# Kernel tuning notes

Hardware: AMD Instinct MI355X
Metric: run time of the kernel (lower is better)

Reference implementation:

```python
"""Hybrid flow-matching backbone: DEPTH layers over latent tokens with an un-noised context prefix.

Inputs : x (BATCH, SEQ, D_MODEL) latent tokens, c (BATCH, D_MODEL) conditioning vector,
         ctx (BATCH, CTX_LEN, D_MODEL) context tokens, c_ctx (D_MODEL,) constant context modulation,
         plus all per-layer parameters.
Output : (BATCH, SEQ, D_MODEL) latent stream after the final RMSNorm.
Even layers: Hyena order-2 long convolution (A) || chunked gMLP spatial gating (B).
Odd layers : bidirectional RG-LRU (C) || multi-scale pooling mixer (D).
Every layer: PEER product-key single-neuron expert channel mixer.
"""
import math
import jax
import jax.numpy as jnp
from jax import lax

D_MODEL = 2048
BATCH = 1
SEQ = 8192
DEPTH = 2

CTX_LEN = 256
N_EVEN = (DEPTH + 1) // 2
N_ODD = DEPTH // 2
RMS_EPS = 1e-6
N_MOD = 6

HY_WIDTH = D_MODEL // 2
HY_ORDER = 2
HY_CONV_W = 3
HY_EMB = 33
HY_BANDS = (HY_EMB - 1) // 2
HY_FFN = 64
HY_N_FILT = 2 * HY_ORDER * HY_WIDTH
HY_DECAY_TARGET = 1e-2
HY_FAST_PCT = 0.3
HY_SLOW_PCT = 1.5
GM_WIDTH = D_MODEL // 2
GM_CHUNK = 128
GM_HEADS = 8
GM_HEAD_DIM = GM_WIDTH // GM_HEADS
EVEN_PROJ = (HY_ORDER + 1) * HY_WIDTH + 2 * GM_WIDTH
LRU_WIDTH = D_MODEL // 2
LRU_HEADS = 8
LRU_HEAD_DIM = LRU_WIDTH // LRU_HEADS
LRU_CONV_W = 4
LRU_C = 8.0
POOL_WIDTH = D_MODEL // 2
POOL_WINDOWS = (2, 4, 8, 16)
POOL_GROUP = POOL_WIDTH // len(POOL_WINDOWS)
ODD_PROJ = 2 * LRU_WIDTH + POOL_WIDTH
PEER_HEADS = 8
PEER_NKEYS = 128
PEER_N = PEER_NKEYS * PEER_NKEYS
PEER_DKEY = 256
PEER_TOPK = 16
PEER_BLOCK = 128


def rmsnorm(x, g):
    x32 = x.astype(jnp.float32)
    y = x32 * lax.rsqrt(jnp.mean(x32 * x32, axis=-1, keepdims=True) + RMS_EPS)
    return y.astype(x.dtype) * g


def modulate(x, shift, scale):
    return x * (1 + scale) + shift


def dwconv_centred(x, w, b):
    '''Depthwise conv over positions with offsets -(W-1)//2 .. W//2, zero padded. x (B,L,C), w (W,C).'''
    width = w.shape[0]
    left = (width - 1) // 2
    L = x.shape[1]
    xp = jnp.pad(x, ((0, 0), (left, width - 1 - left), (0, 0)))
    y = b
    for k in range(width):
        y = y + w[k] * xp[:, k:k + L]
    return y


def hyena_filters(L, w1, b1, w2, b2, w3, freq, deltas):
    '''Implicit filters for a sequence of length L from positions 0..L-1 -> (L, 2 dirs, HY_ORDER, HY_WIDTH).'''
    t = jnp.arange(L, dtype=jnp.float32)
    t_norm = t / max(L - 1, 1)
    bands = jnp.linspace(1e-4, HY_BANDS - 1, HY_BANDS, dtype=jnp.float32)
    ang = (2.0 * math.pi / L) * t[:, None] * bands[None, :]
    feats = jnp.concatenate([t_norm[:, None], jnp.cos(ang), -jnp.sin(ang)], axis=-1)
    h = jnp.sin(freq * (feats @ w1 + b1))
    h = jnp.sin(freq * (h @ w2 + b2))
    h = (h @ w3) * jnp.exp(-t_norm[:, None] * jnp.abs(deltas))
    h = h.astype(jnp.float32).reshape(L, 2, HY_ORDER, HY_WIDTH)
    return h / jnp.sum(jnp.abs(h), axis=(0, 1), keepdims=True)


def long_conv_bidir(u, h_fwd, h_bwd):
    '''y[t] = sum_{s<=t} h_fwd[t-s] u[s] + sum_{s>t} h_bwd[s-t-1] u[s], via FFT of size 2L. u (B,L,C).'''
    L = u.shape[1]
    k = jnp.concatenate([h_fwd, h_bwd[::-1]], axis=0)
    U = jnp.fft.rfft(u.astype(jnp.float32), n=2 * L, axis=1)
    K = jnp.fft.rfft(k, n=2 * L, axis=0)
    y = jnp.fft.irfft(U * K[None], n=2 * L, axis=1)[:, :L]
    return y.astype(u.dtype)


def even_mixer(h, w_in, conv_w, conv_b, f_w1, f_b1, f_w2, f_b2, f_w3, f_freq, f_deltas, hy_bias,
               gm_norm, gm_ws, gm_bs, w_out):
    '''Hyena head groups || chunked gMLP head groups on one sequence h (B,L,D).'''
    B, L, _ = h.shape
    proj = h @ w_in
    za = dwconv_centred(proj[..., :(HY_ORDER + 1) * HY_WIDTH], conv_w, conv_b)
    parts = jnp.split(za, HY_ORDER + 1, axis=-1)
    filt = hyena_filters(L, f_w1, f_b1, f_w2, f_b2, f_w3, f_freq, f_deltas)
    z = parts[0]
    for n in range(HY_ORDER):
        z = parts[n + 1] * (long_conv_bidir(z, filt[:, 0, n], filt[:, 1, n]) + hy_bias[n] * z)
    u, vg = jnp.split(jax.nn.gelu(proj[..., (HY_ORDER + 1) * HY_WIDTH:]), 2, axis=-1)
    vg = rmsnorm(vg, gm_norm).reshape(B, L // GM_CHUNK, GM_CHUNK, GM_HEADS, GM_HEAD_DIM)
    s = jnp.einsum('hpq,bnqhc->bnphc', gm_ws, vg) + gm_bs.T[:, :, None]
    yb = u * s.reshape(B, L, GM_WIDTH)
    return jnp.concatenate([z, yb], axis=-1) @ w_out


def linear_scan(a, b, h0, reverse):
    '''h_t = a_t h_{t-1} + b_t (reverse: h_t = a_t h_{t+1} + b_t); h0 is the state before the first step.'''
    if reverse:
        b = b.at[:, -1].add(a[:, -1] * h0)
    else:
        b = b.at[:, 0].add(a[:, 0] * h0)

    def combine(e1, e2):
        a1, b1 = e1
        a2, b2 = e2
        return a1 * a2, a2 * b1 + b2

    _, hs = lax.associative_scan(combine, (a, b), reverse=reverse, axis=1)
    return hs


def rglru_direction(xr, w_a, b_a, w_x, b_x, lam, h0, reverse):
    B, L, _ = xr.shape
    x32 = xr.astype(jnp.float32)
    xh = x32.reshape(B, L, LRU_HEADS, LRU_HEAD_DIM)
    r = jax.nn.sigmoid(jnp.einsum('blhi,hij->blhj', xh, w_a).reshape(B, L, LRU_WIDTH) + b_a)
    i = jax.nn.sigmoid(jnp.einsum('blhi,hij->blhj', xh, w_x).reshape(B, L, LRU_WIDTH) + b_x)
    log_a = -LRU_C * r * jax.nn.softplus(-lam)
    a = jnp.exp(log_a)
    b = jnp.sqrt(-jnp.expm1(2.0 * log_a)) * (i * x32)
    return linear_scan(a, b, h0, reverse)


def multiscale_pool(xp, w, b, scale):
    '''Four channel groups: centred mean over windows 2/4/8/16 minus the token, per-group linear, per-channel scale.'''
    B, L, _ = xp.shape
    t = jnp.arange(L)
    outs = []
    for g, win in enumerate(POOL_WINDOWS):
        xg = xp[..., g * POOL_GROUP:(g + 1) * POOL_GROUP].astype(jnp.float32)
        cs = jnp.concatenate([jnp.zeros((B, 1, POOL_GROUP), jnp.float32), jnp.cumsum(xg, axis=1)], axis=1)
        lo = jnp.clip(t - win // 2, 0, L)
        hi = jnp.clip(t + win // 2, 0, L)
        mean = (cs[:, hi] - cs[:, lo]) / (hi - lo).astype(jnp.float32)[None, :, None]
        outs.append((mean - xg).astype(xp.dtype) @ w[g] + b[g])
    return jnp.concatenate(outs, axis=-1) * scale


def odd_mixer(h, init_f, init_b, w_in, conv_w, conv_b, lru_wa, lru_ba, lru_wx, lru_bx, lru_lam,
              pool_w, pool_b, pool_scale, w_out, with_output):
    '''RG-LRU head groups || pooling channel groups on one sequence; returns (output or None, final scan states).'''
    proj = h @ w_in
    xr = dwconv_centred(proj[..., LRU_WIDTH:2 * LRU_WIDTH], conv_w, conv_b)
    hf = rglru_direction(xr, lru_wa[0], lru_ba[0], lru_wx[0], lru_bx[0], lru_lam[0], init_f, False)
    hb = rglru_direction(xr, lru_wa[1], lru_ba[1], lru_wx[1], lru_bx[1], lru_lam[1], init_b, True)
    states = (hf[:, -1], hb[:, 0])
    if not with_output:
        return None, states
    yc = jax.nn.gelu(proj[..., :LRU_WIDTH]) * (hf + hb).astype(h.dtype)
    yd = multiscale_pool(proj[..., 2 * LRU_WIDTH:], pool_w, pool_b, pool_scale)
    return jnp.concatenate([yc, yd], axis=-1) @ w_out, states


def peer(h, q_w, sub_keys, u_tab, v_tab):
    '''Product-key retrieval of single-neuron experts. h (B,L,D) -> (B,L,D).'''
    B, L, D = h.shape
    T = B * L
    hf = h.reshape(T, D)
    q = (hf @ q_w).reshape(T, PEER_HEADS, 2, PEER_DKEY // 2).astype(jnp.float32)
    s = jnp.einsum('thsk,hsnk->thsn', q, sub_keys.astype(jnp.float32))
    s_top, i_top = lax.top_k(s, PEER_TOPK)
    cand = (s_top[:, :, 0, :, None] + s_top[:, :, 1, None, :]).reshape(T, PEER_HEADS, PEER_TOPK * PEER_TOPK)
    c_top, c_idx = lax.top_k(cand, PEER_TOPK)
    idx_a = jnp.take_along_axis(i_top[:, :, 0], c_idx // PEER_TOPK, axis=-1)
    idx_b = jnp.take_along_axis(i_top[:, :, 1], c_idx % PEER_TOPK, axis=-1)
    expert = idx_a * PEER_NKEYS + idx_b
    gate = jax.nn.softmax(c_top, axis=-1).astype(h.dtype)
    nb = T // PEER_BLOCK

    def block(args):
        xb, eb, gb = args
        act = jax.nn.gelu(jnp.einsum('td,thkd->thk', xb, u_tab[eb]))
        return jnp.einsum('thk,thkd->td', gb * act, v_tab[eb])

    out = lax.map(block, (hf.reshape(nb, PEER_BLOCK, D),
                          expert.reshape(nb, PEER_BLOCK, PEER_HEADS, PEER_TOPK),
                          gate.reshape(nb, PEER_BLOCK, PEER_HEADS, PEER_TOPK)))
    return out.reshape(B, L, D)


def setup_inputs(seed: int = 0) -> dict:
    key = jax.random.key(seed)
    ks = iter(jax.random.split(key, 64))
    D = D_MODEL

    def nrm(shape, scale):
        return scale * jax.random.normal(next(ks), shape, jnp.float32)

    min_decay = math.log(HY_DECAY_TARGET) / HY_SLOW_PCT
    max_decay = math.log(HY_DECAY_TARGET) / HY_FAST_PCT
    deltas = jnp.linspace(min_decay, max_decay, HY_N_FILT, dtype=jnp.float32)[None]
    hy_deltas = deltas * (1.0 + nrm((N_EVEN, HY_N_FILT), 0.05))
    a_pow = jax.random.uniform(next(ks), (N_ODD, 2, LRU_WIDTH), jnp.float32, 0.9, 0.999)
    s_lam = a_pow ** (1.0 / LRU_C)
    lru_lam = jnp.log(s_lam) - jnp.log1p(-s_lam)
    return {
        'x': nrm((BATCH, SEQ, D), 1.0),
        'c': nrm((BATCH, D), 1.0),
        'ctx': nrm((BATCH, CTX_LEN, D), 1.0),
        'c_ctx': nrm((D,), 1.0),
        'ada_w': nrm((DEPTH, D, N_MOD * D), 0.5 * D ** -0.5),
        'ada_b': nrm((DEPTH, N_MOD * D), 0.02),
        'norm_mix': 1.0 + nrm((DEPTH, D), 0.05),
        'norm_ffn': 1.0 + nrm((DEPTH, D), 0.05),
        'norm_final': 1.0 + nrm((D,), 0.05),
        'ev_w_in': nrm((N_EVEN, D, EVEN_PROJ), D ** -0.5),
        'ev_conv_w': nrm((N_EVEN, HY_CONV_W, (HY_ORDER + 1) * HY_WIDTH), HY_CONV_W ** -0.5),
        'ev_conv_b': nrm((N_EVEN, (HY_ORDER + 1) * HY_WIDTH), 0.02),
        'hy_w1': nrm((N_EVEN, HY_EMB, HY_FFN), HY_EMB ** -0.5),
        'hy_b1': nrm((N_EVEN, HY_FFN), 0.1),
        'hy_w2': nrm((N_EVEN, HY_FFN, HY_FFN), HY_FFN ** -0.5),
        'hy_b2': nrm((N_EVEN, HY_FFN), 0.1),
        'hy_w3': nrm((N_EVEN, HY_FFN, HY_N_FILT), HY_FFN ** -0.5),
        'hy_freq': 1.0 + nrm((N_EVEN, HY_FFN), 0.05),
        'hy_deltas': hy_deltas,
        'hy_bias': nrm((N_EVEN, HY_ORDER, HY_WIDTH), 0.5),
        'gm_norm': 1.0 + nrm((N_EVEN, GM_WIDTH), 0.05),
        'gm_ws': nrm((N_EVEN, GM_HEADS, GM_CHUNK, GM_CHUNK), GM_CHUNK ** -0.5),
        'gm_bs': 1.0 + nrm((N_EVEN, GM_HEADS, GM_CHUNK), 0.02),
        'ev_w_out': nrm((N_EVEN, D, D), D ** -0.5),
        'od_w_in': nrm((N_ODD, D, ODD_PROJ), D ** -0.5),
        'od_conv_w': nrm((N_ODD, LRU_CONV_W, LRU_WIDTH), LRU_CONV_W ** -0.5),
        'od_conv_b': nrm((N_ODD, LRU_WIDTH), 0.02),
        'lru_wa': nrm((N_ODD, 2, LRU_HEADS, LRU_HEAD_DIM, LRU_HEAD_DIM), LRU_HEAD_DIM ** -0.5),
        'lru_ba': nrm((N_ODD, 2, LRU_WIDTH), 0.02),
        'lru_wx': nrm((N_ODD, 2, LRU_HEADS, LRU_HEAD_DIM, LRU_HEAD_DIM), LRU_HEAD_DIM ** -0.5),
        'lru_bx': nrm((N_ODD, 2, LRU_WIDTH), 0.02),
        'lru_lam': lru_lam,
        'pool_w': nrm((N_ODD, len(POOL_WINDOWS), POOL_GROUP, POOL_GROUP), POOL_GROUP ** -0.5),
        'pool_b': nrm((N_ODD, len(POOL_WINDOWS), POOL_GROUP), 0.02),
        'pool_scale': 1.0 + nrm((N_ODD, POOL_WIDTH), 0.05),
        'od_w_out': nrm((N_ODD, D, D), D ** -0.5),
        'peer_q': nrm((DEPTH, D, PEER_HEADS * PEER_DKEY), D ** -0.5),
        'peer_keys': nrm((DEPTH, PEER_HEADS, 2, PEER_NKEYS, PEER_DKEY // 2), (PEER_DKEY // 2) ** -0.5),
        'peer_u': nrm((DEPTH, PEER_N, D), D ** -0.5),
        'peer_v': nrm((DEPTH, PEER_N, D), PEER_HEADS ** -0.5),
    }


def reference(x, c, ctx, c_ctx, ada_w, ada_b, norm_mix, norm_ffn, norm_final,
              ev_w_in, ev_conv_w, ev_conv_b, hy_w1, hy_b1, hy_w2, hy_b2, hy_w3, hy_freq, hy_deltas, hy_bias,
              gm_norm, gm_ws, gm_bs, ev_w_out,
              od_w_in, od_conv_w, od_conv_b, lru_wa, lru_ba, lru_wx, lru_bx, lru_lam,
              pool_w, pool_b, pool_scale, od_w_out,
              peer_q, peer_keys, peer_u, peer_v):
    xc = ctx
    for l in range(DEPTH):
        last = l == DEPTH - 1
        sh1, sc1, g1, sh2, sc2, g2 = jnp.split((jax.nn.silu(c) @ ada_w[l] + ada_b[l])[:, None, :], N_MOD, axis=-1)
        csh1, csc1, cg1, csh2, csc2, cg2 = jnp.split(jax.nn.silu(c_ctx) @ ada_w[l] + ada_b[l], N_MOD, axis=-1)
        hx = modulate(rmsnorm(x, norm_mix[l]), sh1, sc1)
        if l % 2 == 0:
            e = l // 2
            ev_args = (ev_w_in[e], ev_conv_w[e], ev_conv_b[e], hy_w1[e], hy_b1[e], hy_w2[e], hy_b2[e], hy_w3[e],
                       hy_freq[e], hy_deltas[e], hy_bias[e], gm_norm[e], gm_ws[e], gm_bs[e], ev_w_out[e])
            x = x + g1 * even_mixer(hx, *ev_args)
            if not last:
                hc = modulate(rmsnorm(xc, norm_mix[l]), csh1, csc1)
                xc = xc + cg1 * even_mixer(hc, *ev_args)
        else:
            o = l // 2
            od_args = (od_w_in[o], od_conv_w[o], od_conv_b[o], lru_wa[o], lru_ba[o], lru_wx[o], lru_bx[o],
                       lru_lam[o], pool_w[o], pool_b[o], pool_scale[o], od_w_out[o])
            hc = modulate(rmsnorm(xc, norm_mix[l]), csh1, csc1)
            zero_state = jnp.zeros((hc.shape[0], LRU_WIDTH), jnp.float32)
            yc, (st_f, st_b) = odd_mixer(hc, zero_state, zero_state, *od_args, with_output=not last)
            y, _ = odd_mixer(hx, st_f, st_b, *od_args, with_output=True)
            x = x + g1 * y
            if not last:
                xc = xc + cg1 * yc
        x = x + g2 * peer(modulate(rmsnorm(x, norm_ffn[l]), sh2, sc2), peer_q[l], peer_keys[l], peer_u[l], peer_v[l])
        if not last:
            xc = xc + cg2 * peer(modulate(rmsnorm(xc, norm_ffn[l]), csh2, csc2),
                                 peer_q[l], peer_keys[l], peer_u[l], peer_v[l])
    return rmsnorm(x, norm_final)
```

## Files before the change

kernel.hip:

```cpp
#include <hip/hip_runtime.h>
#include <hip/hip_cooperative_groups.h>
#include <stdint.h>
#include <cstdio>
namespace cg = cooperative_groups;

#ifndef ONE_LAUNCH
#define ONE_LAUNCH 1
#endif

typedef unsigned short bf16_t;
using bf16x8 = __attribute__((ext_vector_type(8))) short;
using f32x4 = __attribute__((ext_vector_type(4))) float;
using u32x4 = __attribute__((ext_vector_type(4))) unsigned int;
using u32x2 = __attribute__((ext_vector_type(2))) unsigned int;
__device__ __forceinline__ u32x4 mk4(unsigned a, unsigned b, unsigned c, unsigned d) { u32x4 r; r.x = a; r.y = b; r.z = c; r.w = d; return r; }
__device__ __forceinline__ u32x2 mk2(unsigned a, unsigned b) { u32x2 r; r.x = a; r.y = b; return r; }

#define TS 8448
#define TX 8192
#define DM 2048
#define NPH 19
#ifndef ONLY_PH
#define ONLY_PH -1
#endif
#define PHON(k) (ONLY_PH < 0 || ONLY_PH == (k))
#ifndef REP_P0
#define REP_P0 1
#endif
#ifndef REP_GEMM
#define REP_GEMM 1
#endif
#ifndef REP_P3
#define REP_P3 1
#endif
#ifndef REP_P18
#define REP_P18 1
#endif
#ifndef REP_TOPK
#define REP_TOPK 1
#endif
#ifndef REP_L1S
#define REP_L1S 1
#endif

struct P {
  const float *x, *c, *ctx, *cctx, *ada_w, *ada_b, *norm_mix, *norm_ffn, *norm_final;
  const float *ev_w_in, *ev_conv_w, *ev_conv_b, *hy_w1, *hy_b1, *hy_w2, *hy_b2, *hy_w3, *hy_freq, *hy_deltas, *hy_bias;
  const float *gm_norm, *gm_ws, *gm_bs, *ev_w_out;
  const float *od_w_in, *od_conv_w, *od_conv_b, *lru_wa, *lru_ba, *lru_wx, *lru_bx, *lru_lam, *pool_w, *pool_b, *pool_scale, *od_w_out;
  const float *peer_q, *peer_keys, *peer_u, *peer_v;
  float* out;
  float* MOD;
  bf16_t* H2B;
  bf16_t* W3T;
  bf16_t* WT_EVIN;
  bf16_t* WT_EVOUT;
  bf16_t* WT_ODIN;
  bf16_t* WT_ODOUT;
  bf16_t* WT_PQ;
  bf16_t* WG;
  bf16_t* KEYB;
  bf16_t* GMWS;
  bf16_t* WTPOOL;
  unsigned char* UB;
  unsigned char* VB;
  float* SU;
  float* SV;
  bf16_t* ABUF0;
  bf16_t* ABUF1;
  float* PROJT;
  float* PROJ1;
  float* XR;
  bf16_t* XRB;
  bf16_t* PD;
  bf16_t* FILT;
  float* Z1;
  float* ABA;
  float* ABB;
  float* XA;
  bf16_t* QB;
  float* SC;
  float2* AGG;
  unsigned* BAR;
};

__device__ __forceinline__ bf16_t f2bf(float f) {
  uint32_t u = __float_as_uint(f);
  u += 0x7FFFu + ((u >> 16) & 1u);
  return (bf16_t)(u >> 16);
}
__device__ __forceinline__ float bf2f(bf16_t b) { return __uint_as_float(((uint32_t)b) << 16); }
__device__ __forceinline__ uint32_t pack2(float a, float b) { return (uint32_t)f2bf(a) | ((uint32_t)f2bf(b) << 16); }
__device__ __forceinline__ float bflo(uint32_t u) { return __uint_as_float(u << 16); }
__device__ __forceinline__ float bfhi(uint32_t u) { return __uint_as_float(u & 0xFFFF0000u); }
__device__ __forceinline__ float gelu_f(float x) {
  float u = 0.7978845608028654f * (x + 0.044715f * x * x * x);
  return x / (1.f + __expf(-2.f * u));
}
__device__ __forceinline__ float sigmoid_f(float x) { return 1.f / (1.f + __expf(-x)); }
__device__ __forceinline__ float wave_sum(float v) {
#pragma unroll
  for (int o = 32; o >= 1; o >>= 1) v += __shfl_xor(v, o);
  return v;
}
__device__ __forceinline__ uint32_t wave_max_u32(uint32_t v) {
#pragma unroll
  for (int o = 32; o >= 1; o >>= 1) { uint32_t t = (uint32_t)__shfl_xor((int)v, o); v = v > t ? v : t; }
  return v;
}
__device__ __forceinline__ uint32_t fkey(float f) { uint32_t u = __float_as_uint(f); return (u & 0x80000000u) ? ~u : (u | 0x80000000u); }
__device__ __forceinline__ float funkey(uint32_t k) { uint32_t u = (k & 0x80000000u) ? (k & 0x7FFFFFFFu) : ~k; return __uint_as_float(u); }

#define LDS_S 72
template <int NI>
__device__ __forceinline__ void gemm_core_t(f32x4 (&acc)[4][NI], const bf16_t* __restrict__ A, int lda,
                                            const bf16_t* __restrict__ Bt, int ldb, int K, bf16_t* sA, bf16_t* sB) {
  const int tid = threadIdx.x, lane = tid & 63, wid = tid >> 6, wr = wid >> 1, wc = wid & 1;
  const int lr = tid >> 3, lc = (tid & 7) * 8;
#pragma unroll
  for (int i = 0; i < 4; ++i)
#pragma unroll
    for (int j = 0; j < NI; ++j) acc[i][j] = (f32x4){0.f, 0.f, 0.f, 0.f};
  u32x4 ra[4], rb[NI];
#pragma unroll
  for (int i = 0; i < 4; ++i) ra[i] = *(const u32x4*)(A + (size_t)(lr + 32 * i) * lda + lc);
#pragma unroll
  for (int i = 0; i < NI; ++i) rb[i] = *(const u32x4*)(Bt + (size_t)(lr + 32 * i) * ldb + lc);
  const int nk = K >> 6;
  for (int kt = 0; kt < nk; ++kt) {
    __syncthreads();
#pragma unroll
    for (int i = 0; i < 4; ++i) *(u32x4*)(sA + (lr + 32 * i) * LDS_S + lc) = ra[i];
#pragma unroll
    for (int i = 0; i < NI; ++i) *(u32x4*)(sB + (lr + 32 * i) * LDS_S + lc) = rb[i];
    __syncthreads();
    if (kt + 1 < nk) {
      const int ko = (kt + 1) * 64;
#pragma unroll
      for (int i = 0; i < 4; ++i) ra[i] = *(const u32x4*)(A + (size_t)(lr + 32 * i) * lda + ko + lc);
#pragma unroll
      for (int i = 0; i < NI; ++i) rb[i] = *(const u32x4*)(Bt + (size_t)(lr + 32 * i) * ldb + ko + lc);
    }
    bf16x8 af[2][4], bfr[2][NI];
#pragma unroll
    for (int ks = 0; ks < 2; ++ks) {
#pragma unroll
      for (int mi = 0; mi < 4; ++mi)
        af[ks][mi] = *(const bf16x8*)(sA + (wr * 64 + mi * 16 + (lane & 15)) * LDS_S + ks * 32 + (lane >> 4) * 8);
#pragma unroll
      for (int ni = 0; ni < NI; ++ni)
        bfr[ks][ni] = *(const bf16x8*)(sB + (wc * 16 * NI + ni * 16 + (lane & 15)) * LDS_S + ks * 32 + (lane >> 4) * 8);
    }
#pragma unroll
    for (int ks = 0; ks < 2; ++ks)
#pragma unroll
      for (int mi = 0; mi < 4; ++mi)
#pragma unroll
        for (int ni = 0; ni < NI; ++ni)
          acc[mi][ni] = __builtin_amdgcn_mfma_f32_16x16x32_bf16(af[ks][mi], bfr[ks][ni], acc[mi][ni], 0, 0, 0);
  }
}
__device__ __forceinline__ void gemm_core(f32x4 (&acc)[4][4], const bf16_t* __restrict__ A, int lda,
                                          const bf16_t* __restrict__ Bt, int ldb, int K, bf16_t* sA, bf16_t* sB) {
  gemm_core_t<4>(acc, A, lda, Bt, ldb, K, sA, sB);
}

template <class Epi>
__device__ __forceinline__ void gemm_phase(const bf16_t* A, int lda, const bf16_t* Bt, int ldb, int M, int N, int K,
                                           char* smem, int bid, int nb, Epi epi) {
  const int numM = M >> 7, numN = N >> 7;
  bf16_t* sA = (bf16_t*)smem;
  bf16_t* sB = sA + 128 * LDS_S;
  const int lane = threadIdx.x & 63, wid = threadIdx.x >> 6, wr = wid >> 1, wc = wid & 1;
  const int total = numM * numN;
  const int full = (total / nb) * nb;
  const int vb = ((nb & 7) == 0) ? (bid & 7) * (nb >> 3) + (bid >> 3) : bid;
  auto tile_of = [&](int id, int& mt, int& nt) {
    const int gsz = 8 * numN, g = id / gsz, fm = g * 8;
    const int rows = (numM - fm) < 8 ? (numM - fm) : 8;
    const int r = id - g * gsz;
    mt = fm + r % rows; nt = r / rows;
  };
  for (int id = vb; id < full; id += nb) {
    int mt, nt;
    tile_of(id, mt, nt);
    f32x4 acc[4][4];
    gemm_core_t<4>(acc, A + (size_t)mt * 128 * lda, lda, Bt + (size_t)nt * 128 * ldb, ldb, K, sA, sB);
#pragma unroll
    for (int mi = 0; mi < 4; ++mi)
#pragma unroll
      for (int ni = 0; ni < 4; ++ni)
        epi(mt * 128 + wr * 64 + mi * 16 + (lane >> 4) * 4, nt * 128 + wc * 64 + ni * 16 + (lane & 15), acc[mi][ni]);
  }
  for (int u = vb; u < (total - full) * 4; u += nb) {
    const int id = full + (u >> 2), qd = u & 3;
    int mt, nt;
    tile_of(id, mt, nt);
    f32x4 acc[4][1];
    gemm_core_t<1>(acc, A + (size_t)mt * 128 * lda, lda, Bt + (size_t)(nt * 128 + qd * 32) * ldb, ldb, K, sA, sB);
#pragma unroll
    for (int mi = 0; mi < 4; ++mi)
      epi(mt * 128 + wr * 64 + mi * 16 + (lane >> 4) * 4, nt * 128 + qd * 32 + wc * 16 + (lane & 15), acc[mi][0]);
  }
}

__device__ __forceinline__ void ph_ada(const P& p, char* smem, int bid, int nb, int layer) {
  float* sc = (float*)smem;
  float* sx = sc + 2048;
  float* red = sx + 2048;
  const int tid = threadIdx.x;
  bool loaded = false;
  for (int item0 = bid; item0 < 384; item0 += nb) {
    const int item = item0 + layer * 384;
    if (!loaded) {
      for (int i = tid; i < 2048; i += 256) {
        float v = p.c[i]; sc[i] = v * sigmoid_f(v);
        float w = p.cctx[i]; sx[i] = w * sigmoid_f(w);
      }
      __syncthreads();
      loaded = true;
    }
    const int l = item / 384, cgp = item % 384;
    const int col = cgp * 32 + (tid & 31), kg = tid >> 5;
    const float* w = p.ada_w + (size_t)l * 2048 * 12288 + col;
    float a0 = 0.f, a1 = 0.f;
#pragma unroll 16
    for (int k = kg; k < 2048; k += 8) {
      float wv = w[(size_t)k * 12288];
      a0 += sc[k] * wv; a1 += sx[k] * wv;
    }
    red[(kg * 32 + (tid & 31)) * 2 + 0] = a0;
    red[(kg * 32 + (tid & 31)) * 2 + 1] = a1;
    __syncthreads();
    if (tid < 64) {
      const int cc = tid & 31, which = tid >> 5;
      float s = 0.f;
#pragma unroll
      for (int g = 0; g < 8; ++g) s += red[(g * 32 + cc) * 2 + which];
      const int colo = cgp * 32 + cc;
      p.MOD[(size_t)(l * 2 + which) * 12288 + colo] = s + p.ada_b[l * 12288 + colo];
    }
    __syncthreads();
  }
  __syncthreads();
}

__device__ __forceinline__ void ph_h2(const P& p, char* smem, int bid, int nb) {
  float* feats = (float*)smem;
  float* h1 = feats + 160;
  float* w1s = feats + 512;
  float* w2s = w1s + 33 * 64;
  const int tid = threadIdx.x, r = tid >> 6, j = tid & 63;
  if (bid < 2112) {
    for (int i = tid; i < 33 * 64; i += 256) w1s[i] = p.hy_w1[i];
    for (int i = tid; i < 64 * 64; i += 256) w2s[i] = p.hy_w2[i];
  }
  const float b1 = p.hy_b1[j], b2 = p.hy_b2[j], fr = p.hy_freq[j];
  __syncthreads();
  for (int item = bid; item < 2112; item += nb) {
    const int row = item * 4 + r;
    const int L = row < TX ? TX : 256;
    const int t = row < TX ? row : row - TX;
    if (j < 33) {
      const float tn = (float)t / (float)(L - 1);
      float f;
      if (j == 0) f = tn;
      else {
        const int bi = (j - 1) & 15;
        const float band = 1e-4f + (float)bi * ((15.f - 1e-4f) / 15.f);
        const float ang = (6.283185307179586f / (float)L) * (float)t * band;
        f = (j <= 16) ? cosf(ang) : -sinf(ang);
      }
      feats[r * 36 + j] = f;
    }
    __syncthreads();
    float a = b1;
#pragma unroll
    for (int i = 0; i < 33; ++i) a += feats[r * 36 + i] * w1s[i * 64 + j];
    h1[r * 64 + j] = sinf(fr * a);
    __syncthreads();
    float a2 = b2;
#pragma unroll 16
    for (int i = 0; i < 64; ++i) a2 += h1[r * 64 + i] * w2s[i * 64 + j];
    p.H2B[(size_t)row * 64 + j] = f2bf(sinf(fr * a2));
  }
  __syncthreads();
}

using f32x2 = __attribute__((ext_vector_type(2))) float;
#ifndef FP6_ORDER
#define FP6_ORDER 1
#endif
using v16f = __attribute__((ext_vector_type(16))) float;
using v32f = __attribute__((ext_vector_type(32))) float;
using v6u = __attribute__((ext_vector_type(6))) unsigned int;
#define ROWB 1536
__device__ __forceinline__ void ph_tables(const P& p, int bid, int nb) {
  const int lane = threadIdx.x & 63, w = threadIdx.x >> 6;
  for (int r = bid * 4 + w; r < 65536; r += nb * 4) {
    const int tb = r >> 15, row = r & 32767;
    const float* src = (tb ? p.peer_v : p.peer_u) + (size_t)row * 2048 + lane * 32;
    unsigned char* dst = (tb ? p.VB : p.UB) + (size_t)row * ROWB;
    f32x4 v[8];
    float amax = 0.f;
#pragma unroll
    for (int q = 0; q < 8; ++q) {
      v[q] = *(const f32x4*)(src + q * 4);
      amax = fmaxf(amax, fmaxf(fmaxf(fabsf(v[q].x), fabsf(v[q].y)), fmaxf(fabsf(v[q].z), fabsf(v[q].w))));
    }
#pragma unroll
    for (int o = 32; o >= 1; o >>= 1) amax = fmaxf(amax, __shfl_xor(amax, o));
    const float sc = (amax > 0.f) ? exp2f(floorf(log2f(7.5f / amax))) : 1.f;
    v16f a, b;
#pragma unroll
    for (int k = 0; k < 16; ++k) {
#if FP6_ORDER == 0
      const int ia = k, ib = 16 + k;
#else
      const int ia = 2 * k, ib = 2 * k + 1;
#endif
      a[k] = v[ia >> 2][ia & 3] * sc;
      b[k] = v[ib >> 2][ib & 3] * sc;
    }
    const v6u pk = __builtin_amdgcn_cvt_scalef32_2xpk16_fp6_f32(a, b, 1.0f);
#pragma unroll
    for (int jc = 0; jc < 3; ++jc) *(u32x2*)(dst + jc * 512 + lane * 8) = mk2(pk[2 * jc], pk[2 * jc + 1]);
    if (lane == 0) (tb ? p.SV : p.SU)[row] = 1.f / sc;
  }
}

__device__ __forceinline__ void transpose_job(const float* src, bf16_t* dst, int K, int N, int batch, char* smem, int bid, int nb) {
  float* s = (float*)smem;
  const int tid = threadIdx.x;
  const int tK = K >> 6, tN = N >> 6, per = tK * tN, total = batch * per;
  for (int item = bid; item < total; item += nb) {
    const int b = item / per, rem = item % per, tk = rem / tN, tn = rem % tN;
    const float* sp = src + (size_t)b * K * N + (size_t)(tk * 64) * N + tn * 64;
#pragma unroll
    for (int i = 0; i < 4; ++i) {
      const int row = (tid >> 4) + 16 * i, c4 = (tid & 15) * 4;
      float4 v = *(const float4*)(sp + (size_t)row * N + c4);
      s[row * 65 + c4 + 0] = v.x; s[row * 65 + c4 + 1] = v.y; s[row * 65 + c4 + 2] = v.z; s[row * 65 + c4 + 3] = v.w;
    }
    __syncthreads();
    const int n = tid >> 2, kq = tid & 3;
    uint32_t w[8];
#pragma unroll
    for (int e = 0; e < 8; ++e) w[e] = pack2(s[(kq * 16 + 2 * e) * 65 + n], s[(kq * 16 + 2 * e + 1) * 65 + n]);
    bf16_t* d = dst + (size_t)b * N * K + (size_t)(tn * 64 + n) * K + tk * 64 + kq * 16;
    *(u32x4*)d = mk4(w[0], w[1], w[2], w[3]);
    *(u32x4*)(d + 8) = mk4(w[4], w[5], w[6], w[7]);
    __syncthreads();
  }
}

__device__ __forceinline__ void ph_small_convert(const P& p, int bid, int nb) {
  const int gt = bid * 256 + threadIdx.x, gs = nb * 256;
  for (int i = gt; i < 2 * 16 * 128 * 128; i += gs) {
    const int k = i & 127, n = (i >> 7) & 127, hh = (i >> 14) & 15, dir = i >> 18;
    const int wc = n >> 6, ni = (n >> 4) & 3, l = n & 15;
    const int type = ni & 1, cl = (wc * 2 + (ni >> 1)) * 16 + l;
    const int h = hh >> 1, half = hh & 1, j = half * 64 + cl;
    const float* src = type ? p.lru_wx : p.lru_wa;
    p.WG[i] = f2bf(src[((size_t)(dir * 8 + h) * 128 + k) * 128 + j]);
  }
  for (int i = gt; i < 2 * 16 * 128 * 128; i += gs) p.KEYB[i] = f2bf(p.peer_keys[i]);
  for (int i = gt; i < 8 * 128 * 128; i += gs) p.GMWS[i] = f2bf(p.gm_ws[i]);
}

__device__ __forceinline__ void ph_norm(const float* srcx, const float* srcc, int nrows, const float* gnorm, const float* modx,
                        const float* modc, int shIdx, int scIdx, bf16_t* dst, int bid, int nb) {
  const int lane = threadIdx.x & 63, w = threadIdx.x >> 6;
  for (int row = bid * 4 + w; row < nrows; row += nb * 4) {
    const float* s = row < TX ? srcx + (size_t)row * DM : srcc + (size_t)(row - TX) * DM;
    const float* md = row < TX ? modx : modc;
    float4 v[8];
    float ss = 0.f;
#pragma unroll
    for (int i = 0; i < 8; ++i) {
      v[i] = ((const float4*)s)[i * 64 + lane];
      ss += v[i].x * v[i].x + v[i].y * v[i].y + v[i].z * v[i].z + v[i].w * v[i].w;
    }
    ss = wave_sum(ss);
    const float rstd = rsqrtf(ss * (1.f / DM) + 1e-6f);
#pragma unroll
    for (int i = 0; i < 8; ++i) {
      const int d = (i * 64 + lane) * 4;
      const float4 g = *(const float4*)(gnorm + d);
      const float4 sc = *(const float4*)(md + scIdx * DM + d);
      const float4 sh = *(const float4*)(md + shIdx * DM + d);
      const float y0 = v[i].x * rstd * g.x * (1.f + sc.x) + sh.x;
      const float y1 = v[i].y * rstd * g.y * (1.f + sc.y) + sh.y;
      const float y2 = v[i].z * rstd * g.z * (1.f + sc.z) + sh.z;
      const float y3 = v[i].w * rstd * g.w * (1.f + sc.w) + sh.w;
      *(u32x2*)(dst + (size_t)row * DM + d) = mk2(pack2(y0, y1), pack2(y2, y3));
    }
  }
}

__device__ __forceinline__ float conv3_at(const P& p, int part, int ch, int toff, int L, int s) {
  const int c = part * 1024 + ch;
  const float* row = p.PROJT + (size_t)c * TS + toff;
  float v = p.ev_conv_b[c] + p.ev_conv_w[3072 + c] * row[s];
  if (s > 0) v += p.ev_conv_w[c] * row[s - 1];
  if (s < L - 1) v += p.ev_conv_w[2 * 3072 + c] * row[s + 1];
  return v;
}

__device__ __forceinline__ float4 conv3_vec4(const P& p, int part, int ch, int toff, int L, int s0) {
  const int c = part * 1024 + ch;
  const float* row = p.PROJT + (size_t)c * TS + toff;
  const float4 m = *(const float4*)(row + s0);
  const float l = (s0 > 0) ? row[s0 - 1] : 0.f;
  const float r = (s0 + 4 < L) ? row[s0 + 4] : 0.f;
  const float b = p.ev_conv_b[c], w0 = p.ev_conv_w[c], w1 = p.ev_conv_w[3072 + c], w2 = p.ev_conv_w[2 * 3072 + c];
  float4 o;
  o.x = b + w0 * l + w1 * m.x + w2 * m.y;
  o.y = b + w0 * m.x + w1 * m.y + w2 * m.z;
  o.z = b + w0 * m.y + w1 * m.z + w2 * m.w;
  o.w = b + w0 * m.z + w1 * m.w + w2 * r;
  return o;
}

#define C3_LOAD(M, Lf, Rt, part, s0) { const float* row_ = p.PROJT + (size_t)((part) * 1024 + ch) * TS + toff; \
    M = *(const f32x4*)(row_ + (s0)); Lf = ((s0) > 0) ? row_[(s0) - 1] : 0.f; Rt = ((s0) + 4 < L) ? row_[(s0) + 4] : 0.f; }
__device__ __forceinline__ f32x4 c3_eval(f32x4 m, float l, float r, float b, float w0, float w1, float w2) {
  f32x4 o;
  o.x = b + w0 * l + w1 * m.x + w2 * m.y;
  o.y = b + w0 * m.x + w1 * m.y + w2 * m.z;
  o.z = b + w0 * m.y + w1 * m.z + w2 * m.w;
  o.w = b + w0 * m.z + w1 * m.w + w2 * r;
  return o;
}

template <int SEQ>
__device__ __forceinline__ void hyena_item(const P& p, char* smem, int ch) {
  constexpr int L = SEQ ? 256 : TX;
  constexpr int toff = SEQ ? TX : 0;
  constexpr int nB = L >> 7;
  constexpr int NT = SEQ ? 1 : 4;
  bf16_t* KK = (bf16_t*)smem;
  float* ybuf = (float*)smem;
  bf16_t* UP = (bf16_t*)(smem + 34816);
  bf16_t* CP = (bf16_t*)(smem + 51712);
  float* red = (float*)(smem + 59904);
  const int tid = threadIdx.x, lane = tid & 63, w = tid >> 6;
  for (int n = 0; n < 2; ++n) {
    const bf16_t* ff = p.FILT + (size_t)(n * 1024 + ch) * TS + toff;
    const bf16_t* fb = p.FILT + (size_t)(2048 + n * 1024 + ch) * TS + toff;
    float sabs = 0.f;
    {
      constexpr int NKK = ((2 * L) / 8 + 255) / 256;
      u32x4 kv[NKK];
#pragma unroll
      for (int k = 0; k < NKK; ++k) {
        const int idx = (tid + 256 * k) * 8;
        kv[k] = mk4(0u, 0u, 0u, 0u);
        if (idx < 2 * L) kv[k] = (idx >= L) ? *(const u32x4*)(ff + (idx - L)) : *(const u32x4*)(fb + (L - 8 - idx));
      }
#pragma unroll
      for (int k = 0; k < NKK; ++k) {
        const int idx = (tid + 256 * k) * 8;
        if (idx < 2 * L) {
          u32x4 v = kv[k];
          if (idx < L) {
            const u32x4 r = v;
            v.x = (r.w >> 16) | (r.w << 16); v.y = (r.z >> 16) | (r.z << 16); v.z = (r.y >> 16) | (r.y << 16); v.w = (r.x >> 16) | (r.x << 16);
          }
          sabs += fabsf(bflo(v.x)) + fabsf(bfhi(v.x)) + fabsf(bflo(v.y)) + fabsf(bfhi(v.y)) + fabsf(bflo(v.z)) + fabsf(bfhi(v.z)) + fabsf(bflo(v.w)) + fabsf(bfhi(v.w));
          *(u32x4*)(KK + (idx >> 7) * 136 + (idx & 127)) = v;
        }
      }
    }
    sabs = wave_sum(sabs);
    if (lane == 0) red[w] = sabs;
    const float cb0 = p.ev_conv_b[ch], cw00 = p.ev_conv_w[ch], cw01 = p.ev_conv_w[3072 + ch], cw02 = p.ev_conv_w[2 * 3072 + ch];
    {
      constexpr int NUP = ((L + 256) / 4 + 255) / 256;
      if (n == 0) {
        constexpr int CH = SEQ ? 1 : 3;
#pragma unroll 1
        for (int k0 = 0; k0 < NUP; k0 += CH) {
          f32x4 cm[CH]; float cl[CH], cr[CH];
#pragma unroll
          for (int k = 0; k < CH; ++k) {
            const int s0 = (tid + 256 * (k0 + k)) * 4 - 128;
            cm[k] = (f32x4){0.f, 0.f, 0.f, 0.f}; cl[k] = 0.f; cr[k] = 0.f;
            if (s0 >= 0 && s0 < L) C3_LOAD(cm[k], cl[k], cr[k], 0, s0)
          }
#pragma unroll
          for (int k = 0; k < CH; ++k) {
            const int iv = tid + 256 * (k0 + k), s0 = iv * 4 - 128;
            if (iv < (L + 256) / 4) {
              f32x4 u = (f32x4){0.f, 0.f, 0.f, 0.f};
              if (s0 >= 0 && s0 < L) u = c3_eval(cm[k], cl[k], cr[k], cb0, cw00, cw01, cw02);
              *(u32x2*)(UP + iv * 4) = mk2(pack2(u.x, u.y), pack2(u.z, u.w));
            }
          }
        }
      } else {
        f32x4 zv[NUP];
#pragma unroll
        for (int k = 0; k < NUP; ++k) {
          const int s0 = (tid + 256 * k) * 4 - 128;
          zv[k] = (f32x4){0.f, 0.f, 0.f, 0.f};
          if (s0 >= 0 && s0 < L) zv[k] = *(const f32x4*)(p.Z1 + (size_t)ch * TS + toff + s0);
        }
#pragma unroll
        for (int k = 0; k < NUP; ++k) {
          const int iv = tid + 256 * k;
          if (iv < (L + 256) / 4) *(u32x2*)(UP + iv * 4) = mk2(pack2(zv[k].x, zv[k].y), pack2(zv[k].z, zv[k].w));
        }
      }
    }
    __syncthreads();
    const float invS = 1.f / (red[0] + red[1] + red[2] + red[3]);

    f32x4 acc[2][NT];
#pragma unroll
    for (int a = 0; a < 2; ++a)
#pragma unroll
      for (int b = 0; b < NT; ++b) acc[a][b] = (f32x4){0.f, 0.f, 0.f, 0.f};

    auto build_window = [&](int c, int buf) {
      const int sg = tid >> 5, y0 = (tid & 31) * 8;
      uint32_t wv[4] = {0u, 0u, 0u, 0u};
      if (y0 < 248) {
        const int base = (c + 1) * 128 - 1 - y0 - sg + 128;
#pragma unroll
        for (int e = 0; e < 4; ++e) wv[e] = (uint32_t)UP[base - 2 * e] | ((uint32_t)UP[base - 2 * e - 1] << 16);
      }
      *(u32x4*)(CP + buf * 2048 + sg * 256 + y0) = mk4(wv[0], wv[1], wv[2], wv[3]);
    };
    build_window(0, 0);
    __syncthreads();
    for (int c = 0; c <= nB; ++c) {
      const int buf = c & 1;
      if (c < nB) build_window(c + 1, buf ^ 1);
      const bf16_t* cp = CP + buf * 2048;
      bf16x8 aF[2][2], bF[2][NT];
      const bf16_t* kbase[NT];
#pragma unroll
      for (int nt = 0; nt < NT; ++nt) {
        int e = nt * 16 + (lane & 15);
        if (e > nB - 1) e = nB - 1;
        kbase[nt] = KK + (e - c + nB) * 136 + 8 * (lane >> 4);
      }
      const bf16_t* abase = cp + 120 + 8 * (lane >> 4) - 8 * (lane & 15);
#pragma unroll
      for (int mi = 0; mi < 2; ++mi) aF[0][mi] = *(const bf16x8*)(abase + (7 - (2 * w + mi)) * 256);
#pragma unroll
      for (int nt = 0; nt < NT; ++nt) bF[0][nt] = *(const bf16x8*)(kbase[nt]);
#pragma unroll
      for (int js = 0; js < 4; ++js) {
        if (js < 3) {
#pragma unroll
          for (int mi = 0; mi < 2; ++mi) aF[(js + 1) & 1][mi] = *(const bf16x8*)(abase + (7 - (2 * w + mi)) * 256 + 32 * (js + 1));
#pragma unroll
          for (int nt = 0; nt < NT; ++nt) bF[(js + 1) & 1][nt] = *(const bf16x8*)(kbase[nt] + 32 * (js + 1));
        }
#pragma unroll
        for (int nt = 0; nt < NT; ++nt)
#pragma unroll
          for (int mi = 0; mi < 2; ++mi)
            acc[mi][nt] = __builtin_amdgcn_mfma_f32_16x16x32_bf16(aF[js & 1][mi], bF[js & 1][nt], acc[mi][nt], 0, 0, 0);
      }
      __syncthreads();
    }
#pragma unroll
    for (int mi = 0; mi < 2; ++mi)
#pragma unroll
      for (int nt = 0; nt < NT; ++nt) {
        const int e = nt * 16 + (lane & 15);
        if (e < nB) {
#pragma unroll
          for (int j = 0; j < 4; ++j) {
            const int rho = (lane >> 4) * 4 + j;
            const int tau = (2 * w + mi) + 8 * rho;
            ybuf[e * 128 + tau] = acc[mi][nt][j] * invS;
          }
        }
      }
    __syncthreads();
    const float bias = p.hy_bias[n * 1024 + ch];
    {
      constexpr int NE = (L / 4 + 255) / 256;
      const int pa = (n == 0) ? 1 : 2;
      const float pb = p.ev_conv_b[pa * 1024 + ch], pw0 = p.ev_conv_w[pa * 1024 + ch], pw1 = p.ev_conv_w[3072 + pa * 1024 + ch], pw2 = p.ev_conv_w[2 * 3072 + pa * 1024 + ch];
      constexpr int CE = SEQ ? 1 : 4;
#pragma unroll 1
      for (int k0 = 0; k0 < NE; k0 += CE) {
        f32x4 am[CE], bm[CE];
        float al[CE], ar[CE], bl[CE], br[CE];
#pragma unroll
        for (int k = 0; k < CE; ++k) {
          const int t0 = (tid + 256 * (k0 + k)) * 4;
          am[k] = (f32x4){0.f, 0.f, 0.f, 0.f}; bm[k] = am[k]; al[k] = 0.f; ar[k] = 0.f; bl[k] = 0.f; br[k] = 0.f;
          if (t0 < L) {
            C3_LOAD(am[k], al[k], ar[k], pa, t0)
            if (n == 0) C3_LOAD(bm[k], bl[k], br[k], 0, t0)
            else bm[k] = *(const f32x4*)(p.Z1 + (size_t)ch * TS + toff + t0);
          }
        }
#pragma unroll
        for (int k = 0; k < CE; ++k) {
          const int t0 = (tid + 256 * (k0 + k)) * 4;
          if (t0 < L) {
            const f32x4 y = *(const f32x4*)(ybuf + t0);
            const f32x4 xm = c3_eval(am[k], al[k], ar[k], pb, pw0, pw1, pw2);
            if (n == 0) {
              const f32x4 v = c3_eval(bm[k], bl[k], br[k], cb0, cw00, cw01, cw02);
              f32x4 z;
              z.x = xm.x * (y.x + bias * v.x); z.y = xm.y * (y.y + bias * v.y); z.z = xm.z * (y.z + bias * v.z); z.w = xm.w * (y.w + bias * v.w);
              *(f32x4*)(p.Z1 + (size_t)ch * TS + toff + t0) = z;
            } else {
              const f32x4 z1 = bm[k];
              bf16_t* o = p.ABUF1 + (size_t)(toff + t0) * DM + ch;
              o[0] = f2bf(xm.x * (y.x + bias * z1.x));
              o[DM] = f2bf(xm.y * (y.y + bias * z1.y));
              o[2 * DM] = f2bf(xm.z * (y.z + bias * z1.z));
              o[3 * DM] = f2bf(xm.w * (y.w + bias * z1.w));
            }
          }
        }
      }
    }
    __threadfence_block();
    __syncthreads();
  }
}

__device__ __forceinline__ void gmlp_item(const P& p, char* smem, int n, int h) {
  bf16_t* Bt = (bf16_t*)smem;
  float* rs = (float*)(smem + 34816);
  const int tid = threadIdx.x, lane = tid & 63, w = tid >> 6;
  const float* VG = p.PROJT + (size_t)4096 * TS + n * 128;
  {
    const int c8 = tid >> 5, q4 = (tid & 31) * 4;
    float4 s4 = make_float4(0.f, 0.f, 0.f, 0.f);
#pragma unroll 16
    for (int c = c8; c < 1024; c += 8) {
      const float4 v = *(const float4*)(VG + (size_t)c * TS + q4);
      s4.x += v.x * v.x; s4.y += v.y * v.y; s4.z += v.z * v.z; s4.w += v.w * v.w;
    }
    float* rs8 = rs + 128;
    *(float4*)(rs8 + c8 * 128 + q4) = s4;
  }
  __syncthreads();
  if (tid < 128) {
    float a = 0.f;
#pragma unroll
    for (int g = 0; g < 8; ++g) a += rs[128 + g * 128 + tid];
    rs[tid] = rsqrtf(a * (1.f / 1024.f) + 1e-6f);
  }
  __syncthreads();
  {
    const int c = tid >> 1, q0 = (tid & 1) * 64;
    const float g = p.gm_norm[h * 128 + c];
    const float* src = VG + (size_t)(h * 128 + c) * TS + q0;
#pragma unroll 4
    for (int i = 0; i < 16; ++i) {
      const float4 v = *(const float4*)(src + 4 * i);
      const int q = q0 + 4 * i;
      *(u32x2*)(Bt + c * 136 + q) = mk2(pack2(v.x * rs[q] * g, v.y * rs[q + 1] * g), pack2(v.z * rs[q + 2] * g, v.w * rs[q + 3] * g));
    }
  }
  __syncthreads();
  f32x4 acc[2][8];
#pragma unroll
  for (int a = 0; a < 2; ++a)
#pragma unroll
    for (int b = 0; b < 8; ++b) acc[a][b] = (f32x4){0.f, 0.f, 0.f, 0.f};
  const bf16_t* Aw = p.GMWS + (size_t)h * 128 * 128;
  bf16x8 afA[4][2];
#pragma unroll
  for (int ks = 0; ks < 4; ++ks)
#pragma unroll
    for (int mi = 0; mi < 2; ++mi)
      afA[ks][mi] = *(const bf16x8*)(Aw + (32 * w + 16 * mi + (lane & 15)) * 128 + ks * 32 + (lane >> 4) * 8);
#pragma unroll
  for (int ks = 0; ks < 4; ++ks) {
    bf16x8 bB[8];
#pragma unroll
    for (int ni = 0; ni < 8; ++ni) bB[ni] = *(const bf16x8*)(Bt + (ni * 16 + (lane & 15)) * 136 + ks * 32 + (lane >> 4) * 8);
#pragma unroll
    for (int ni = 0; ni < 8; ++ni)
#pragma unroll
      for (int mi = 0; mi < 2; ++mi)
        acc[mi][ni] = __builtin_amdgcn_mfma_f32_16x16x32_bf16(afA[ks][mi], bB[ni], acc[mi][ni], 0, 0, 0);
  }
#pragma unroll
  for (int mi = 0; mi < 2; ++mi)
#pragma unroll
    for (int ni = 0; ni < 8; ++ni) {
      const int c = ni * 16 + (lane & 15);
      const int p0 = 32 * w + 16 * mi + (lane >> 4) * 4;
      const float4 u = *(const float4*)(p.PROJT + (size_t)(3072 + h * 128 + c) * TS + n * 128 + p0);
      const float uu[4] = {u.x, u.y, u.z, u.w};
#pragma unroll
      for (int j = 0; j < 4; ++j) {
        const int pp = p0 + j;
        const float s = acc[mi][ni][j] + p.gm_bs[h * 128 + pp];
        p.ABUF1[(size_t)(n * 128 + pp) * DM + 1024 + h * 128 + c] = f2bf(uu[j] * s);
      }
    }
  __syncthreads();
}

#define BF8(dst, o, q) dst[o + 0] = bflo(q.x); dst[o + 1] = bfhi(q.x); dst[o + 2] = bflo(q.y); dst[o + 3] = bfhi(q.y); \
                       dst[o + 4] = bflo(q.z); dst[o + 5] = bfhi(q.z); dst[o + 6] = bflo(q.w); dst[o + 7] = bfhi(q.w);
template <int LAST>
__device__ __forceinline__ void ph_peer(const P& p, int layer, int ntok, char* smem, int bid, int nb) {
  const int tid = threadIdx.x, lane = tid & 63, w = tid >> 6;
  int* sExp = (int*)smem + w * 32;
  float* sGate = (float*)(smem + 512) + w * 32;
  uint32_t* LL = (uint32_t*)(smem + 1024) + w * 128;
  float* sPart = (float*)(smem + 4096);
  float* sRed = (float*)(smem + 4096 + 32768);
  const unsigned char* UBl = p.UB + (size_t)layer * 16384 * ROWB;
  const unsigned char* VBl = p.VB + (size_t)layer * 16384 * ROWB;
  const float* SUl = p.SU + layer * 16384;
  const float* SVl = p.SV + layer * 16384;
  const bf16_t* HP = LAST ? p.ABUF1 : p.ABUF0;
  float scv[8];
  if (bid < ntok) {
    const float* sp = p.SC + (size_t)bid * DM + w * 512 + lane;
#pragma unroll
    for (int k = 0; k < 8; ++k) scv[k] = sp[k * 64];
  }
  for (int t = bid; t < ntok; t += nb) {
    for (int rep_ = 0; rep_ < REP_TOPK; ++rep_) {
      uint32_t key[4][2], prefix[4];
      int need[4];
#pragma unroll
      for (int g = 0; g < 4; ++g) {
        key[g][0] = (((fkey(scv[g * 2 + 0]) + 0x2000u) >> 14) << 7) | (uint32_t)lane;
        key[g][1] = (((fkey(scv[g * 2 + 1]) + 0x2000u) >> 14) << 7) | (uint32_t)(lane + 64);
        prefix[g] = 0u; need[g] = 16;
      }
#pragma unroll 4
      for (int bit = 24; bit >= 0; --bit) {
        const uint32_t mh = ~((1u << bit) - 1u);
#pragma unroll
        for (int g = 0; g < 4; ++g) {
          const uint32_t cand = prefix[g] | (1u << bit);
          const int c = __popcll(__ballot((key[g][0] & mh) == cand)) + __popcll(__ballot((key[g][1] & mh) == cand));
          const bool ge_ = c >= need[g];
          prefix[g] = ge_ ? cand : prefix[g];
          need[g] = ge_ ? need[g] : need[g] - c;
        }
      }
#pragma unroll
      for (int g = 0; g < 4; ++g) {
        const bool q0 = key[g][0] >= prefix[g], q1 = key[g][1] >= prefix[g];
        const unsigned long long b0 = __ballot(q0), b1 = __ballot(q1);
        const int r0 = __builtin_amdgcn_mbcnt_hi((unsigned)(b0 >> 32), __builtin_amdgcn_mbcnt_lo((unsigned)b0, 0u));
        const int r1 = __popcll(b0) + __builtin_amdgcn_mbcnt_hi((unsigned)(b1 >> 32), __builtin_amdgcn_mbcnt_lo((unsigned)b1, 0u));
        uint32_t* Ls = LL + (g >> 1) * 48 + (g & 1) * 16;
        if (q0) Ls[r0 & 15] = key[g][0];
        if (q1) Ls[r1 & 15] = key[g][1];
      }
      const int ci_ = lane >> 2, jb = (lane & 3) * 4;
      uint32_t pk[2][4], cpre[2];
      int cneed[2];
#pragma unroll
      for (int hh = 0; hh < 2; ++hh) {
        const float s0 = funkey((LL[hh * 48 + ci_] >> 7) << 14);
#pragma unroll
        for (int jj = 0; jj < 4; ++jj) {
          const float s1 = funkey((LL[hh * 48 + 16 + jb + jj] >> 7) << 14);
          pk[hh][jj] = (((fkey(s0 + s1) + 0x2000u) >> 14) << 8) | (uint32_t)(ci_ * 16 + jb + jj);
        }
        cpre[hh] = 0u; cneed[hh] = 16;
      }
#pragma unroll 4
      for (int bit = 25; bit >= 0; --bit) {
        const uint32_t mh = ~((1u << bit) - 1u);
#pragma unroll
        for (int hh = 0; hh < 2; ++hh) {
          const uint32_t cand = cpre[hh] | (1u << bit);
          const int c = __popcll(__ballot((pk[hh][0] & mh) == cand)) + __popcll(__ballot((pk[hh][1] & mh) == cand)) +
                        __popcll(__ballot((pk[hh][2] & mh) == cand)) + __popcll(__ballot((pk[hh][3] & mh) == cand));
          const bool ge_ = c >= cneed[hh];
          cpre[hh] = ge_ ? cand : cpre[hh];
          cneed[hh] = ge_ ? cneed[hh] : cneed[hh] - c;
        }
      }
#pragma unroll
      for (int hh = 0; hh < 2; ++hh) {
        uint32_t* L0 = LL + hh * 48;
        uint32_t* L1 = L0 + 16;
        uint32_t* L2 = L0 + 32;
        int basec = 0;
#pragma unroll
        for (int jj = 0; jj < 4; ++jj) {
          const bool q = pk[hh][jj] >= cpre[hh];
          const unsigned long long bq = __ballot(q);
          const int r = basec + __builtin_amdgcn_mbcnt_hi((unsigned)(bq >> 32), __builtin_amdgcn_mbcnt_lo((unsigned)bq, 0u));
          if (q) L2[r & 15] = pk[hh][jj];
          basec += __popcll(bq);
        }
        const uint32_t mine = L2[lane & 15];
        const int cidx = (int)(mine & 255u);
        const float cv = funkey((mine >> 8) << 14);
        const int ia = (int)(L0[(cidx >> 4) & 15] & 127u);
        const int ib = (int)(L1[cidx & 15] & 127u);
        float mx = cv;
#pragma unroll
        for (int o = 8; o >= 1; o >>= 1) mx = fmaxf(mx, __shfl_xor(mx, o));
        const float ev = __expf(cv - mx);
        float sum = ev;
#pragma unroll
        for (int o = 8; o >= 1; o >>= 1) sum += __shfl_xor(sum, o);
        if (lane < 16) {
          sExp[hh * 16 + lane] = ia * 128 + ib;
          sGate[hh * 16 + lane] = ev / sum;
        }
      }
    }
    if (t + nb < ntok) {
      const float* sp = p.SC + (size_t)(t + nb) * DM + w * 512 + lane;
#pragma unroll
      for (int k = 0; k < 8; ++k) scv[k] = sp[k * 64];
    }
    u32x4 xq[4];
    {
      const u32x4* xr = (const u32x4*)(HP + (size_t)t * DM) + lane * 4;
#pragma unroll
      for (int q = 0; q < 4; ++q) xq[q] = xr[q];
    }
    float acc[32];
#pragma unroll
    for (int i = 0; i < 32; ++i) acc[i] = 0.f;
    u32x2 ub[2][3], vb[2][3];
    int ex[2], exn[2];
#pragma unroll
    for (int e = 0; e < 2; ++e) {
      exn[e] = __builtin_amdgcn_readfirstlane(sExp[e]);
      const u32x2* ur = (const u32x2*)(UBl + (size_t)exn[e] * ROWB) + lane;
#pragma unroll
      for (int jc = 0; jc < 3; ++jc) ub[e][jc] = ur[jc * 64];
    }
#pragma unroll 1
    for (int eb = 0; eb < 32; eb += 2) {
      float d[2];
#pragma unroll
      for (int e = 0; e < 2; ++e) {
        ex[e] = exn[e];
        v6u pk;
        pk[0] = ub[e][0].x; pk[1] = ub[e][0].y; pk[2] = ub[e][1].x; pk[3] = ub[e][1].y; pk[4] = ub[e][2].x; pk[5] = ub[e][2].y;
        const v32f uu = __builtin_amdgcn_cvt_scalef32_pk32_f32_fp6(pk, 1.0f);
        float sdot = 0.f;
#pragma unroll
        for (int q = 0; q < 4; ++q) {
          sdot += bflo(xq[q].x) * uu[q * 8 + 0] + bfhi(xq[q].x) * uu[q * 8 + 1] + bflo(xq[q].y) * uu[q * 8 + 2] + bfhi(xq[q].y) * uu[q * 8 + 3] +
                  bflo(xq[q].z) * uu[q * 8 + 4] + bfhi(xq[q].z) * uu[q * 8 + 5] + bflo(xq[q].w) * uu[q * 8 + 6] + bfhi(xq[q].w) * uu[q * 8 + 7];
        }
        d[e] = sdot;
        __builtin_amdgcn_sched_barrier(0);
      }
#pragma unroll
      for (int e = 0; e < 2; ++e) {
        const u32x2* vr = (const u32x2*)(VBl + (size_t)ex[e] * ROWB) + lane;
#pragma unroll
        for (int jc = 0; jc < 3; ++jc) vb[e][jc] = vr[jc * 64];
      }
      if (eb + 2 < 32) {
#pragma unroll
        for (int e = 0; e < 2; ++e) {
          exn[e] = __builtin_amdgcn_readfirstlane(sExp[eb + 2 + e]);
          const u32x2* ur = (const u32x2*)(UBl + (size_t)exn[e] * ROWB) + lane;
#pragma unroll
          for (int jc = 0; jc < 3; ++jc) ub[e][jc] = ur[jc * 64];
        }
      }
#pragma unroll
      for (int o = 32; o >= 1; o >>= 1) {
#pragma unroll
        for (int e = 0; e < 2; ++e) d[e] += __shfl_xor(d[e], o);
      }
#pragma unroll
      for (int e = 0; e < 2; ++e) {
        const float wg = sGate[eb + e] * gelu_f(d[e] * SUl[ex[e]]) * SVl[ex[e]];
        v6u pk;
        pk[0] = vb[e][0].x; pk[1] = vb[e][0].y; pk[2] = vb[e][1].x; pk[3] = vb[e][1].y; pk[4] = vb[e][2].x; pk[5] = vb[e][2].y;
        const v32f vv = __builtin_amdgcn_cvt_scalef32_pk32_f32_fp6(pk, 1.0f);
#pragma unroll
        for (int k = 0; k < 32; ++k) acc[k] += wg * vv[k];
        __builtin_amdgcn_sched_barrier(0);
      }
    }
    {
      float* dst = sPart + w * 2048 + lane * 32;
#pragma unroll
      for (int q = 0; q < 8; ++q) *(float4*)(dst + q * 4) = make_float4(acc[q * 4 + 0], acc[q * 4 + 1], acc[q * 4 + 2], acc[q * 4 + 3]);
    }
    __syncthreads();
    const int d0 = tid * 8;
    float r[8];
    {
      float4 a = *(const float4*)(sPart + d0), b = *(const float4*)(sPart + d0 + 4);
#pragma unroll
      for (int ww = 1; ww < 4; ++ww) {
        const float4 a2 = *(const float4*)(sPart + ww * 2048 + d0), b2 = *(const float4*)(sPart + ww * 2048 + d0 + 4);
        a.x += a2.x; a.y += a2.y; a.z += a2.z; a.w += a2.w; b.x += b2.x; b.y += b2.y; b.z += b2.z; b.w += b2.w;
      }
      r[0] = a.x; r[1] = a.y; r[2] = a.z; r[3] = a.w; r[4] = b.x; r[5] = b.y; r[6] = b.z; r[7] = b.w;
    }
    const int which = (t < TX) ? 0 : 1;
    const float* md = p.MOD + (size_t)(layer * 2 + which) * 12288;
    float* xrow = p.XA + (size_t)t * DM;
    float ss = 0.f;
#pragma unroll
    for (int hq = 0; hq < 2; ++hq) {
      const float4 xv = *(const float4*)(xrow + d0 + hq * 4);
      const float4 g2 = *(const float4*)(md + 5 * DM + d0 + hq * 4);
      float4 o;
      o.x = xv.x + g2.x * r[hq * 4 + 0]; o.y = xv.y + g2.y * r[hq * 4 + 1];
      o.z = xv.z + g2.z * r[hq * 4 + 2]; o.w = xv.w + g2.w * r[hq * 4 + 3];
      r[hq * 4 + 0] = o.x; r[hq * 4 + 1] = o.y; r[hq * 4 + 2] = o.z; r[hq * 4 + 3] = o.w;
      ss += o.x * o.x + o.y * o.y + o.z * o.z + o.w * o.w;
      if (!LAST) *(float4*)(xrow + d0 + hq * 4) = o;
    }
    ss = wave_sum(ss);
    if (lane == 0) sRed[w] = ss;
    __syncthreads();
    const float rstd = rsqrtf((sRed[0] + sRed[1] + sRed[2] + sRed[3]) * (1.f / DM) + 1e-6f);
    if (LAST) {
      float* orow = p.out + (size_t)t * DM;
#pragma unroll
      for (int hq = 0; hq < 2; ++hq) {
        const float4 g = *(const float4*)(p.norm_final + d0 + hq * 4);
        float4 o;
        o.x = r[hq * 4 + 0] * rstd * g.x; o.y = r[hq * 4 + 1] * rstd * g.y; o.z = r[hq * 4 + 2] * rstd * g.z; o.w = r[hq * 4 + 3] * rstd * g.w;
        *(float4*)(orow + d0 + hq * 4) = o;
      }
    } else {
      const float* md1 = p.MOD + (size_t)(2 + which) * 12288;
      const float* gn = p.norm_mix + DM;
      uint32_t o[4];
#pragma unroll
      for (int hq = 0; hq < 2; ++hq) {
        const float4 g = *(const float4*)(gn + d0 + hq * 4);
        const float4 sh = *(const float4*)(md1 + 0 * DM + d0 + hq * 4);
        const float4 sc = *(const float4*)(md1 + 1 * DM + d0 + hq * 4);
        const float y0 = r[hq * 4 + 0] * rstd * g.x * (1.f + sc.x) + sh.x;
        const float y1 = r[hq * 4 + 1] * rstd * g.y * (1.f + sc.y) + sh.y;
        const float y2 = r[hq * 4 + 2] * rstd * g.z * (1.f + sc.z) + sh.z;
        const float y3 = r[hq * 4 + 3] * rstd * g.w * (1.f + sc.w) + sh.w;
        o[hq * 2 + 0] = pack2(y0, y1); o[hq * 2 + 1] = pack2(y2, y3);
      }
      *(u32x4*)(p.ABUF1 + (size_t)t * DM + d0) = mk4(o[0], o[1], o[2], o[3]);
    }
    __syncthreads();
  }
}

__device__ __forceinline__ void ph_scores(const P& p, int ph, char* smem, int bid, int nb) {
  const int tid = threadIdx.x, lane = tid & 63, wid = tid >> 6, wr = wid >> 1, wc = wid & 1;
        const int layer = (ph == 7) ? 0 : 1;
        const int numM = (ph == 7) ? 66 : 64;
        bf16_t* sA = (bf16_t*)smem;
        bf16_t* sB = sA + 128 * LDS_S;
        for (int id = bid; id < numM * 16; id += nb) {
          const int mt = id % numM, hs = id / numM;
          f32x4 acc[4][4];
          gemm_core(acc, p.QB + (size_t)mt * 128 * DM + hs * 128, DM, p.KEYB + (size_t)(layer * 16 + hs) * 128 * 128, 128, 128, sA, sB);
#pragma unroll
          for (int mi = 0; mi < 4; ++mi)
#pragma unroll
            for (int ni = 0; ni < 4; ++ni)
#pragma unroll
              for (int j = 0; j < 4; ++j) {
                const int row = mt * 128 + wr * 64 + mi * 16 + (lane >> 4) * 4 + j;
                const int col = wc * 64 + ni * 16 + (lane & 15);
                p.SC[(size_t)row * DM + hs * 128 + col] = acc[mi][ni][j];
              }
        }
}

#define XB_TMO      128
#define XB_XCNT(j)  (256  + 64 * (j))
#define XB_XSUB(j)  (1280 + 64 * (j))
#define XB_XGEN(j)  (2304 + 64 * (j))
#define XB_TOP      3328
#define XB_TOPGEN   3392
#define XCD_BAR_WORDS 3456
#define XB_SPIN_CAP (1u << 22)
#define LAS __attribute__((address_space(3)))
__device__ __forceinline__ unsigned xb_ld(unsigned* p)              { return __hip_atomic_load(p, __ATOMIC_RELAXED, __HIP_MEMORY_SCOPE_AGENT); }
__device__ __forceinline__ unsigned xb_add(unsigned* p, unsigned v) { return __hip_atomic_fetch_add(p, v, __ATOMIC_RELAXED, __HIP_MEMORY_SCOPE_AGENT); }
__device__ __forceinline__ unsigned xb_xcc_id() { return (unsigned)__builtin_amdgcn_s_getreg((3 << 11) | 20) & 0xFu; }
#define XB_SPIN(cond, bar) do { unsigned _sp = 0; while (cond) { __builtin_amdgcn_s_sleep(1); \
    if ((++_sp & 255u) == 0u) { if (xb_ld(&(bar)[XB_TMO])) break; if (_sp > XB_SPIN_CAP) { atomicAdd(&(bar)[XB_TMO], 1u); break; } } } } while (0)
struct XcdBarrier { unsigned* bar; unsigned x; volatile LAS unsigned* st; };
__device__ __forceinline__ XcdBarrier xcd_barrier_post(unsigned* bar, volatile LAS unsigned* st) {
  XcdBarrier b; b.bar = bar; b.x = xb_xcc_id(); b.st = st;
  if (threadIdx.x == 0) (void)xb_add(&bar[XB_XCNT(b.x)], 1u);
  return b;
}
__device__ __forceinline__ void xcd_barrier_complete(unsigned* bar, unsigned x, unsigned& nloc, unsigned& nx, unsigned G) {
  unsigned sum, cnt, mine, sp = 0u;
  for (;;) {
    sum = 0u; cnt = 0u; mine = 0u;
#pragma unroll
    for (unsigned j = 0; j < 16; ++j) { const unsigned c = xb_ld(&bar[XB_XCNT(j)]); sum += c; cnt += (c > 0u) ? 1u : 0u; mine = (j == x) ? c : mine; }
    if (sum == G) break;
    __builtin_amdgcn_s_sleep(1);
    if ((++sp & 255u) == 0u) { if (xb_ld(&bar[XB_TMO])) break; if (sp > XB_SPIN_CAP) { atomicAdd(&bar[XB_TMO], 1u); break; } }
  }
  nloc = mine > 0u ? mine : 1u; nx = cnt > 0u ? cnt : 1u;
}
__device__ __forceinline__ void xcd_barrier_impl(unsigned* bar, unsigned x, volatile LAS unsigned* st, int tid_, unsigned G_) {
  asm volatile("s_waitcnt vmcnt(0)" ::: "memory");
  __syncthreads();
  if (tid_ == 0) {
    __builtin_amdgcn_s_waitcnt(0);
    const unsigned nloc = st[0], nx = st[1];
    const unsigned old = xb_add(&bar[XB_XSUB(x)], 1u);
    const unsigned gen = old / nloc;
    if (old + 1u == (gen + 1u) * nloc) {
      __builtin_amdgcn_fence(__ATOMIC_RELEASE, "agent");
      asm volatile("s_waitcnt vmcnt(0)" ::: "memory");
      const unsigned og = xb_add(&bar[XB_TOP], 1u);
      const unsigned tg = og / nx;
      if (og + 1u == (tg + 1u) * nx) xb_add(&bar[XB_TOPGEN], 1u);
      else XB_SPIN(xb_ld(&bar[XB_TOPGEN]) == tg, bar);
      __builtin_amdgcn_fence(__ATOMIC_ACQUIRE, "agent");
      xb_add(&bar[XB_XGEN(x)], 1u);
      asm volatile("s_waitcnt vmcnt(0)" ::: "memory");
    } else {
      XB_SPIN(xb_ld(&bar[XB_XGEN(x)]) == gen, bar);
      __builtin_amdgcn_fence(__ATOMIC_ACQUIRE, "agent");
      asm volatile("s_waitcnt vmcnt(0)" ::: "memory");
    }
  }
  __syncthreads();
}

template <bool COOP>
__global__ void __launch_bounds__(256, 2) mega(P p, int ph_lo, int ph_hi) {
  __shared__ __attribute__((aligned(16))) char smem[61424];
  const int bid = blockIdx.x, nb = gridDim.x;
  const int tid = threadIdx.x, lane = tid & 63, wid = tid >> 6;
  const int wr = wid >> 1, wc = wid & 1;
  (void)wr; (void)wc; (void)lane;
  if constexpr (COOP) { if (ph_hi < 0) cg::this_grid().sync(); }
  __shared__ uint4 xb_words;
  XcdBarrier xb;
  xb.bar = p.BAR; xb.x = 0u; xb.st = (volatile LAS unsigned*)&xb_words;
  if constexpr (COOP) {
    if (tid == 0) { xb.st[0] = 0u; xb.st[1] = 0u; }
    __syncthreads();
    xb = xcd_barrier_post(p.BAR, (volatile LAS unsigned*)&xb_words);
    if (tid == 0) {
      unsigned nloc = 1u, nx = 1u;
      xcd_barrier_complete(p.BAR, xb.x, nloc, nx, (unsigned)nb);
      xb.st[0] = nloc; xb.st[1] = nx;
    }
    __syncthreads();
  }
  {
    {
      if (PHON(0) && ph_lo <= 0 && 0 < ph_hi) { const int ph = 0; (void)ph;
        for (int rep_ = 0; rep_ < REP_P0; ++rep_) {
        ph_ada(p, smem, bid, nb, 0);
        ph_h2(p, smem, bid, nb);
        transpose_job(p.hy_w3, p.W3T, 64, 4096, 1, smem, bid, nb);
        transpose_job(p.ev_w_in, p.WT_EVIN, 2048, 5120, 1, smem, bid, nb);
        transpose_job(p.ev_w_out, p.WT_EVOUT, 2048, 2048, 1, smem, bid, nb);
        transpose_job(p.peer_q, p.WT_PQ, 2048, 2048, 1, smem, bid, nb);
        ph_small_convert(p, bid, nb);
        }
        if constexpr (COOP) if (ph + 1 < ph_hi) xcd_barrier_impl(xb.bar, xb.x, xb.st, tid, (unsigned)nb);
      }
      if (PHON(1) && ph_lo <= 1 && 1 < ph_hi) { const int ph = 1; (void)ph;
        for (int rep_ = 0; rep_ < REP_GEMM; ++rep_) {
        ph_norm(p.x, p.ctx, TS, p.norm_mix, p.MOD, p.MOD + 12288, 0, 1, p.ABUF0, bid, nb);
        gemm_phase(p.H2B, 64, p.W3T, 64, TS, 4096, 64, smem, bid, nb, [&](int row0, int col, f32x4 v) {
          const float ad = fabsf(p.hy_deltas[col]);
          float o[4];
#pragma unroll
          for (int j = 0; j < 4; ++j) {
            const int row = row0 + j;
            const float tn = row < TX ? (float)row * (1.f / 8191.f) : (float)(row - TX) * (1.f / 255.f);
            o[j] = v[j] * __expf(-tn * ad);
          }
          *(u32x2*)(p.FILT + (size_t)col * TS + row0) = mk2(pack2(o[0], o[1]), pack2(o[2], o[3]));
        });
        }
        if constexpr (COOP) if (ph + 1 < ph_hi) xcd_barrier_impl(xb.bar, xb.x, xb.st, tid, (unsigned)nb);
      }
      if (PHON(2) && ph_lo <= 2 && 2 < ph_hi) { const int ph = 2; (void)ph;
        for (int rep_ = 0; rep_ < REP_GEMM; ++rep_) {
        gemm_phase(p.ABUF0, DM, p.WT_EVIN, DM, TS, 5120, DM, smem, bid, nb, [&](int row0, int col, f32x4 v) {
          float4 o;
          if (col < 3072) { o.x = v[0]; o.y = v[1]; o.z = v[2]; o.w = v[3]; }
          else { o.x = gelu_f(v[0]); o.y = gelu_f(v[1]); o.z = gelu_f(v[2]); o.w = gelu_f(v[3]); }
          *(float4*)(p.PROJT + (size_t)col * TS + row0) = o;
        });
        }
        if constexpr (COOP) if (ph + 1 < ph_hi) xcd_barrier_impl(xb.bar, xb.x, xb.st, tid, (unsigned)nb);
      }
      if (PHON(3) && ph_lo <= 3 && 3 < ph_hi) { const int ph = 3; (void)ph;
        for (int rep_ = 0; rep_ < REP_P3; ++rep_) {
        const bool conv_first = ((bid / (nb >> 1)) & 1) != 0;
#define LATE_PREP() { ph_tables(p, bid, nb); __syncthreads(); ph_ada(p, smem, bid, nb, 1); \
          transpose_job(p.od_w_in, p.WT_ODIN, 2048, 3072, 1, smem, bid, nb); \
          transpose_job(p.od_w_out, p.WT_ODOUT, 2048, 2048, 1, smem, bid, nb); \
          transpose_job(p.peer_q + (size_t)DM * DM, p.WT_PQ + (size_t)DM * DM, 2048, 2048, 1, smem, bid, nb); \
          transpose_job(p.pool_w, p.WTPOOL, 256, 256, 4, smem, bid, nb); __syncthreads(); }
        if (conv_first) LATE_PREP()
        for (int item = bid; item < 2048 + 528; item += nb) {
          if (item < 1024) hyena_item<0>(p, smem, item);
          else if (item < 2048) hyena_item<1>(p, smem, item - 1024);
          else gmlp_item(p, smem, (item - 2048) >> 3, (item - 2048) & 7);
        }
        if (!conv_first) LATE_PREP()
        }
        if constexpr (COOP) if (ph + 1 < ph_hi) xcd_barrier_impl(xb.bar, xb.x, xb.st, tid, (unsigned)nb);
      }
      if (PHON(4) && ph_lo <= 4 && 4 < ph_hi) { const int ph = 4; (void)ph;
        for (int rep_ = 0; rep_ < REP_GEMM; ++rep_) {
        gemm_phase(p.ABUF1, DM, p.WT_EVOUT, DM, TS, DM, DM, smem, bid, nb, [&](int row0, int col, f32x4 v) {
#pragma unroll
          for (int j = 0; j < 4; ++j) {
            const int row = row0 + j;
            const float base = row < TX ? p.x[(size_t)row * DM + col] : p.ctx[(size_t)(row - TX) * DM + col];
            const float g = p.MOD[(size_t)(row < TX ? 0 : 1) * 12288 + 2 * DM + col];
            p.XA[(size_t)row * DM + col] = base + g * v[j];
          }
        });
        }
        if constexpr (COOP) if (ph + 1 < ph_hi) xcd_barrier_impl(xb.bar, xb.x, xb.st, tid, (unsigned)nb);
      }
      if (PHON(5) && ph_lo <= 5 && 5 < ph_hi) { const int ph = 5; (void)ph;
        ph_norm(p.XA, p.XA + (size_t)TX * DM, TS, p.norm_ffn, p.MOD, p.MOD + 12288, 3, 4, p.ABUF0, bid, nb);
        if constexpr (COOP) if (ph + 1 < ph_hi) xcd_barrier_impl(xb.bar, xb.x, xb.st, tid, (unsigned)nb);
      }
      if (PHON(6) && ph_lo <= 6 && 6 < ph_hi) { const int ph = 6; (void)ph;
        for (int rep_ = 0; rep_ < REP_GEMM; ++rep_) {
        gemm_phase(p.ABUF0, DM, p.WT_PQ, DM, TS, DM, DM, smem, bid, nb, [&](int row0, int col, f32x4 v) {
#pragma unroll
          for (int j = 0; j < 4; ++j) p.QB[(size_t)(row0 + j) * DM + col] = f2bf(v[j]);
        });
        }
        if constexpr (COOP) if (ph + 1 < ph_hi) xcd_barrier_impl(xb.bar, xb.x, xb.st, tid, (unsigned)nb);
      }
      if (PHON(7) && ph_lo <= 7 && 7 < ph_hi) { const int ph = 7; ph_scores(p, 7, smem, bid, nb);
        if constexpr (COOP) if (ph + 1 < ph_hi) xcd_barrier_impl(xb.bar, xb.x, xb.st, tid, (unsigned)nb);
      }
      if (PHON(8) && ph_lo <= 8 && 8 < ph_hi) { const int ph = 8; (void)ph;
        ph_peer<0>(p, 0, TS, smem, bid, nb);
        if constexpr (COOP) if (ph + 1 < ph_hi) xcd_barrier_impl(xb.bar, xb.x, xb.st, tid, (unsigned)nb);
      }
      if (PHON(9) && ph_lo <= 9 && 9 < ph_hi) { const int ph = 9; (void)ph;
        for (int rep_ = 0; rep_ < REP_GEMM; ++rep_) {
        gemm_phase(p.ABUF1, DM, p.WT_ODIN, DM, TS, 3072, DM, smem, bid, nb, [&](int row0, int col, f32x4 v) {
#pragma unroll
          for (int j = 0; j < 4; ++j) p.PROJ1[(size_t)(row0 + j) * 3072 + col] = (col < 1024) ? gelu_f(v[j]) : v[j];
        });
        }
        if constexpr (COOP) if (ph + 1 < ph_hi) xcd_barrier_impl(xb.bar, xb.x, xb.st, tid, (unsigned)nb);
      }
      if (PHON(10) && ph_lo <= 10 && 10 < ph_hi) { const int ph = 10; (void)ph;
        for (int rep_ = 0; rep_ < REP_L1S; ++rep_) {
        for (int idx = bid * 256 + tid; idx < TS * 256; idx += nb * 256) {
          const int t = idx >> 8, c4 = (idx & 255) * 4;
          const int lo = t < TX ? 0 : TX, hi = t < TX ? TX : TS;
          float4 a = *(const float4*)(p.od_conv_b + c4);
#pragma unroll
          for (int k = 0; k < 4; ++k) {
            const int tt = t + k - 1;
            if (tt >= lo && tt < hi) {
              const float4 xv = *(const float4*)(p.PROJ1 + (size_t)tt * 3072 + 1024 + c4);
              const float4 wv = *(const float4*)(p.od_conv_w + k * 1024 + c4);
              a.x += wv.x * xv.x; a.y += wv.y * xv.y; a.z += wv.z * xv.z; a.w += wv.w * xv.w;
            }
          }
          *(float4*)(p.XR + (size_t)t * 1024 + c4) = a;
          *(u32x2*)(p.XRB + (size_t)t * 1024 + c4) = mk2(pack2(a.x, a.y), pack2(a.z, a.w));
        }
        for (int idx = bid * 256 + tid; idx < TX * 256; idx += nb * 256) {
          const int t = idx >> 8, c4 = (idx & 255) * 4;
          const int half = 1 << (c4 >> 8);
          const int lo = (t - half) < 0 ? 0 : (t - half);
          const int hi = (t + half) > TX ? TX : (t + half);
          float4 s = make_float4(0.f, 0.f, 0.f, 0.f);
          for (int q = lo; q < hi; ++q) {
            const float4 xv = *(const float4*)(p.PROJ1 + (size_t)q * 3072 + 2048 + c4);
            s.x += xv.x; s.y += xv.y; s.z += xv.z; s.w += xv.w;
          }
          const float inv = 1.f / (float)(hi - lo);
          const float4 x0 = *(const float4*)(p.PROJ1 + (size_t)t * 3072 + 2048 + c4);
          *(u32x2*)(p.PD + (size_t)t * 1024 + c4) = mk2(pack2(s.x * inv - x0.x, s.y * inv - x0.y), pack2(s.z * inv - x0.z, s.w * inv - x0.w));
        }
        }
        if constexpr (COOP) if (ph + 1 < ph_hi) xcd_barrier_impl(xb.bar, xb.x, xb.st, tid, (unsigned)nb);
      }
      if (PHON(11) && ph_lo <= 11 && 11 < ph_hi) { const int ph = 11; (void)ph;
        for (int rep_ = 0; rep_ < REP_L1S; ++rep_) {
        bf16_t* sA = (bf16_t*)smem;
        bf16_t* sB = sA + 128 * LDS_S;
        for (int id = bid; id < 2112 + 512; id += nb) {
          f32x4 acc[4][4];
          if (id < 2112) {
            const int mt = id % 66, g = id / 66, dir = g >> 4, hh = g & 15, h = hh >> 1, half = hh & 1;
            gemm_core(acc, p.XRB + (size_t)mt * 128 * 1024 + h * 128, 1024, p.WG + (size_t)(dir * 16 + hh) * 128 * 128, 128, 128, sA, sB);
#pragma unroll
            for (int gq = 0; gq < 2; ++gq) {
              const int c = h * 128 + half * 64 + (wc * 2 + gq) * 16 + (lane & 15);
              const float ba = p.lru_ba[dir * 1024 + c], bx = p.lru_bx[dir * 1024 + c];
              const float sp = log1pf(expf(-p.lru_lam[dir * 1024 + c]));
#pragma unroll
              for (int mi = 0; mi < 4; ++mi)
#pragma unroll
                for (int j = 0; j < 4; ++j) {
                  const int t = mt * 128 + wr * 64 + mi * 16 + (lane >> 4) * 4 + j;
                  const float r = sigmoid_f(acc[mi][2 * gq][j] + ba);
                  const float ii = sigmoid_f(acc[mi][2 * gq + 1][j] + bx);
                  const float la = -8.f * r * sp;
                  const float a = expf(la);
                  const float b = sqrtf(-expm1f(2.f * la)) * ii * p.XR[(size_t)t * 1024 + c];
                  p.ABA[((size_t)dir * TS + t) * 1024 + c] = a;
                  p.ABB[((size_t)dir * TS + t) * 1024 + c] = b;
                }
            }
          } else {
            const int id2 = id - 2112, mt = id2 & 63, rest = id2 >> 6, g = rest >> 1, nh = rest & 1;
            gemm_core(acc, p.PD + (size_t)mt * 128 * 1024 + g * 256, 1024, p.WTPOOL + (size_t)g * 256 * 256 + (size_t)nh * 128 * 256, 256, 256, sA, sB);
#pragma unroll
            for (int mi = 0; mi < 4; ++mi)
#pragma unroll
              for (int ni = 0; ni < 4; ++ni) {
                const int cc = g * 256 + nh * 128 + wc * 64 + ni * 16 + (lane & 15);
                const float pb = p.pool_b[cc], ps = p.pool_scale[cc];
#pragma unroll
                for (int j = 0; j < 4; ++j) {
                  const int t = mt * 128 + wr * 64 + mi * 16 + (lane >> 4) * 4 + j;
                  p.ABUF0[(size_t)t * DM + 1024 + cc] = f2bf((acc[mi][ni][j] + pb) * ps);
                }
              }
          }
        }
        }
        if constexpr (COOP) if (ph + 1 < ph_hi) xcd_barrier_impl(xb.bar, xb.x, xb.st, tid, (unsigned)nb);
      }
      if (PHON(12) && ph_lo <= 12 && 12 < ph_hi) { const int ph = 12; (void)ph;
        for (int rep_ = 0; rep_ < REP_L1S; ++rep_) {
        for (int item = bid; item < 2 * 132 * 4; item += nb) {
          const int dir = item / 528, rem = item % 528, k = rem >> 2, c = (rem & 3) * 256 + tid;
          const float* pa = p.ABA + (size_t)dir * TS * 1024 + c;
          const float* pb = p.ABB + (size_t)dir * TS * 1024 + c;
          float Pp = 1.f, H = 0.f;
#pragma unroll 8
          for (int s = 0; s < 64; ++s) {
            const int t = dir ? (k * 64 + 63 - s) : (k * 64 + s);
            const float a = pa[(size_t)t * 1024], b = pb[(size_t)t * 1024];
            H = a * H + b; Pp *= a;
          }
          p.AGG[(size_t)(dir * 132 + k) * 1024 + c] = make_float2(Pp, H);
        }
        }
        if constexpr (COOP) if (ph + 1 < ph_hi) xcd_barrier_impl(xb.bar, xb.x, xb.st, tid, (unsigned)nb);
      }
      if (PHON(13) && ph_lo <= 13 && 13 < ph_hi) { const int ph = 13; (void)ph;
        for (int rep_ = 0; rep_ < REP_L1S; ++rep_) {
        float* hf = (float*)smem;
        for (int item = bid; item < 1024; item += nb) {
          const int k = item >> 3, cb = item & 7, cl = tid & 127, c = cb * 128 + cl, dir = tid >> 7;
          const float2* ag = p.AGG + (size_t)dir * 132 * 1024 + c;
          const int npre = 4 + (dir ? (127 - k) : k);
          float h = 0.f;
#pragma unroll 8
          for (int v = 0; v < npre; ++v) {
            const int q = dir ? (v < 4 ? 131 - v : 131 - v) : (v < 4 ? 128 + v : v - 4);
            const float2 g = ag[(size_t)q * 1024];
            h = g.x * h + g.y;
          }
          const float* pa = p.ABA + (size_t)dir * TS * 1024 + c;
          const float* pb = p.ABB + (size_t)dir * TS * 1024 + c;
          if (dir == 0) {
#pragma unroll 8
            for (int s = 0; s < 64; ++s) {
              const int t = k * 64 + s;
              h = pa[(size_t)t * 1024] * h + pb[(size_t)t * 1024];
              hf[s * 128 + cl] = h;
            }
          }
          __syncthreads();
          if (dir == 1) {
#pragma unroll 8
            for (int s = 63; s >= 0; --s) {
              const int t = k * 64 + s;
              h = pa[(size_t)t * 1024] * h + pb[(size_t)t * 1024];
              const float y = p.PROJ1[(size_t)t * 3072 + c] * (hf[s * 128 + cl] + h);
              p.ABUF0[(size_t)t * DM + c] = f2bf(y);
            }
          }
          __syncthreads();
        }
        }
        if constexpr (COOP) if (ph + 1 < ph_hi) xcd_barrier_impl(xb.bar, xb.x, xb.st, tid, (unsigned)nb);
      }
      if (PHON(14) && ph_lo <= 14 && 14 < ph_hi) { const int ph = 14; (void)ph;
        gemm_phase(p.ABUF0, DM, p.WT_ODOUT, DM, TX, DM, DM, smem, bid, nb, [&](int row0, int col, f32x4 v) {
          const float g = p.MOD[(size_t)2 * 12288 + 2 * DM + col];
#pragma unroll
          for (int j = 0; j < 4; ++j) {
            float* d = p.XA + (size_t)(row0 + j) * DM + col;
            *d = *d + g * v[j];
          }
        });
        if constexpr (COOP) if (ph + 1 < ph_hi) xcd_barrier_impl(xb.bar, xb.x, xb.st, tid, (unsigned)nb);
      }
      if (PHON(15) && ph_lo <= 15 && 15 < ph_hi) { const int ph = 15; (void)ph;
        ph_norm(p.XA, p.XA + (size_t)TX * DM, TX, p.norm_ffn + DM, p.MOD + 2 * 12288, p.MOD + 3 * 12288, 3, 4, p.ABUF1, bid, nb);
        if constexpr (COOP) if (ph + 1 < ph_hi) xcd_barrier_impl(xb.bar, xb.x, xb.st, tid, (unsigned)nb);
      }
      if (PHON(16) && ph_lo <= 16 && 16 < ph_hi) { const int ph = 16; (void)ph;
        for (int rep_ = 0; rep_ < REP_GEMM; ++rep_) {
        gemm_phase(p.ABUF1, DM, p.WT_PQ + (size_t)DM * DM, DM, TX, DM, DM, smem, bid, nb, [&](int row0, int col, f32x4 v) {
#pragma unroll
          for (int j = 0; j < 4; ++j) p.QB[(size_t)(row0 + j) * DM + col] = f2bf(v[j]);
        });
        }
        if constexpr (COOP) if (ph + 1 < ph_hi) xcd_barrier_impl(xb.bar, xb.x, xb.st, tid, (unsigned)nb);
      }
      if (PHON(7) && ph_lo <= 17 && 17 < ph_hi) { const int ph = 17; ph_scores(p, 17, smem, bid, nb);
        if constexpr (COOP) if (ph + 1 < ph_hi) xcd_barrier_impl(xb.bar, xb.x, xb.st, tid, (unsigned)nb);
      }
      if (PHON(18) && ph_lo <= 18 && 18 < ph_hi) { const int ph = 18; (void)ph;
        for (int rep_ = 0; rep_ < REP_P18; ++rep_) {
        ph_peer<1>(p, 1, TX, smem, bid, nb);
        }
        if constexpr (COOP) if (ph + 1 < ph_hi) xcd_barrier_impl(xb.bar, xb.x, xb.st, tid, (unsigned)nb);
      }
    }
  }
}

extern "C" void kernel_launch(void* const* d_in, const int* in_sizes, int n_in, void* d_out, int out_size, void* d_ws,
                              size_t ws_size, hipStream_t stream) {
  P p{};
  const float** pin = (const float**)&p;
  for (int i = 0; i < 40; ++i) pin[i] = (const float*)d_in[i];
  p.out = (float*)d_out;
  char* ws = (char*)d_ws;
  size_t off = 0;
  auto alloc = [&](size_t bytes) { char* r = ws + off; off += (bytes + 255) & ~(size_t)255; return r; };
  p.MOD = (float*)alloc(4 * 12288 * 4);
  p.H2B = (bf16_t*)alloc((size_t)TS * 64 * 2);
  p.W3T = (bf16_t*)alloc((size_t)4096 * 64 * 2);
  p.WT_EVIN = (bf16_t*)alloc((size_t)5120 * 2048 * 2);
  p.WT_EVOUT = (bf16_t*)alloc((size_t)2048 * 2048 * 2);
  p.WT_ODIN = (bf16_t*)alloc((size_t)3072 * 2048 * 2);
  p.WT_ODOUT = (bf16_t*)alloc((size_t)2048 * 2048 * 2);
  p.WT_PQ = (bf16_t*)alloc((size_t)2 * 2048 * 2048 * 2);
  p.WG = (bf16_t*)alloc((size_t)2 * 16 * 128 * 128 * 2);
  p.KEYB = (bf16_t*)alloc((size_t)2 * 16 * 128 * 128 * 2);
  p.GMWS = (bf16_t*)alloc((size_t)8 * 128 * 128 * 2);
  p.WTPOOL = (bf16_t*)alloc((size_t)4 * 256 * 256 * 2);
  p.UB = (unsigned char*)alloc((size_t)2 * 16384 * 2048);
  p.VB = (unsigned char*)alloc((size_t)2 * 16384 * 2048);
  p.SU = (float*)alloc((size_t)2 * 16384 * 4);
  p.SV = (float*)alloc((size_t)2 * 16384 * 4);
  p.ABUF0 = (bf16_t*)alloc((size_t)TS * DM * 2);
  p.ABUF1 = (bf16_t*)alloc((size_t)TS * DM * 2);
  {
    char* r1 = alloc((size_t)5120 * TS * 4);
    p.PROJT = (float*)r1;
    p.PROJ1 = (float*)r1;
    p.XR = (float*)(r1 + (size_t)TS * 3072 * 4);
    p.XRB = (bf16_t*)(r1 + (size_t)TS * 3072 * 4 + (size_t)TS * 1024 * 4);
    p.PD = (bf16_t*)(r1 + (size_t)TS * 3072 * 4 + (size_t)TS * 1024 * 4 + (size_t)TS * 1024 * 2);
  }
  {
    char* r2 = alloc((size_t)2 * 2 * TS * 1024 * 4);
    p.FILT = (bf16_t*)r2;
    p.Z1 = (float*)(r2 + (size_t)4096 * TS * 2);
    p.ABA = (float*)r2;
    p.ABB = (float*)(r2 + (size_t)2 * TS * 1024 * 4);
  }
  p.XA = (float*)alloc((size_t)TS * DM * 4);
  p.QB = (bf16_t*)alloc((size_t)TS * DM * 2);
  p.SC = (float*)alloc((size_t)TS * DM * 4);
  p.AGG = (float2*)alloc((size_t)2 * 132 * 1024 * 8);
  p.BAR = (unsigned*)alloc(XCD_BAR_WORDS * 4);
  if (off > ws_size) { fprintf(stderr, "workspace too small: need %zu have %zu\n", off, ws_size); return; }

#if ONE_LAUNCH
  static int grid_blocks = 0;
  if (!grid_blocks) {
    int dev = 0, cus = 0, per_cu = 0;
    hipGetDevice(&dev);
    hipDeviceGetAttribute(&cus, hipDeviceAttributeMultiprocessorCount, dev);
    hipOccupancyMaxActiveBlocksPerMultiprocessor(&per_cu, mega<true>, 256, 0);
    if (per_cu > 2) per_cu = 2;
    grid_blocks = cus * per_cu;
  }
  int lo = 0, hi = NPH;
  void* args[] = {&p, &lo, &hi};
  hipMemsetAsync(p.BAR, 0, XCD_BAR_WORDS * 4, stream);
  hipError_t e = hipLaunchCooperativeKernel((void*)mega<true>, dim3(grid_blocks), dim3(256), args, 0, stream);
  if (e != hipSuccess) fprintf(stderr, "cooperative launch failed: %s (grid %d)\n", hipGetErrorString(e), grid_blocks);
#else
  for (int ph = 0; ph < NPH; ++ph) mega<false><<<512, 256, 0, stream>>>(p, ph, ph + 1);
#endif
}
```

Baseline: 3.573 ms.

## Rematerialize thread ids per phase and rank top-k candidates before product-key pairing

Introduces an opaque tid_local() helper so threadIdx-derived values are recomputed locally in each phase, not kept live across the whole persistent megakernel. This aims to cut VGPR pressure and spills. The PEER top-k step first sorts each head's 16 per-subkey candidates in LDS by rank counting. It then forms only the 50 pairs (i,j) with (i+1)(j+1)<=16 that can reach the top 16, one per lane, instead of all 256 pairs at four per lane. This removes three quarters of the ballots in the radix select, at the cost of a small in-LDS sort and a pruning argument that must hold exactly.

Measured after the change: 3.519 ms. About the same (-1.5%).

```diff
diff --git a/kernel.hip b/kernel.hip
--- a/kernel.hip
+++ b/kernel.hip
@@ -84,6 +84,7 @@
   unsigned* BAR;
 };
 
+__device__ __forceinline__ int tid_local() { int t_ = (int)threadIdx.x; asm volatile("" : "+v"(t_)); return t_; }
 __device__ __forceinline__ bf16_t f2bf(float f) {
   uint32_t u = __float_as_uint(f);
   u += 0x7FFFu + ((u >> 16) & 1u);
@@ -115,7 +116,7 @@
 template <int NI>
 __device__ __forceinline__ void gemm_core_t(f32x4 (&acc)[4][NI], const bf16_t* __restrict__ A, int lda,
                                             const bf16_t* __restrict__ Bt, int ldb, int K, bf16_t* sA, bf16_t* sB) {
-  const int tid = threadIdx.x, lane = tid & 63, wid = tid >> 6, wr = wid >> 1, wc = wid & 1;
+  const int tid = tid_local(), lane = tid & 63, wid = tid >> 6, wr = wid >> 1, wc = wid & 1;
   const int lr = tid >> 3, lc = (tid & 7) * 8;
 #pragma unroll
   for (int i = 0; i < 4; ++i)
@@ -171,7 +172,7 @@
   const int numM = M >> 7, numN = N >> 7;
   bf16_t* sA = (bf16_t*)smem;
   bf16_t* sB = sA + 128 * LDS_S;
-  const int lane = threadIdx.x & 63, wid = threadIdx.x >> 6, wr = wid >> 1, wc = wid & 1;
+  const int lane = tid_local() & 63, wid = tid_local() >> 6, wr = wid >> 1, wc = wid & 1;
   const int total = numM * numN;
   const int full = (total / nb) * nb;
   const int vb = ((nb & 7) == 0) ? (bid & 7) * (nb >> 3) + (bid >> 3) : bid;
@@ -208,7 +209,7 @@
   float* sc = (float*)smem;
   float* sx = sc + 2048;
   float* red = sx + 2048;
-  const int tid = threadIdx.x;
+  const int tid = tid_local();
   bool loaded = false;
   for (int item0 = bid; item0 < 384; item0 += nb) {
     const int item = item0 + layer * 384;
@@ -250,7 +251,7 @@
   float* h1 = feats + 160;
   float* w1s = feats + 512;
   float* w2s = w1s + 33 * 64;
-  const int tid = threadIdx.x, r = tid >> 6, j = tid & 63;
+  const int tid = tid_local(), r = tid >> 6, j = tid & 63;
   if (bid < 2112) {
     for (int i = tid; i < 33 * 64; i += 256) w1s[i] = p.hy_w1[i];
     for (int i = tid; i < 64 * 64; i += 256) w2s[i] = p.hy_w2[i];
@@ -296,7 +297,7 @@
 using v6u = __attribute__((ext_vector_type(6))) unsigned int;
 #define ROWB 1536
 __device__ __forceinline__ void ph_tables(const P& p, int bid, int nb) {
-  const int lane = threadIdx.x & 63, w = threadIdx.x >> 6;
+  const int lane = tid_local() & 63, w = tid_local() >> 6;
   for (int r = bid * 4 + w; r < 65536; r += nb * 4) {
     const int tb = r >> 15, row = r & 32767;
     const float* src = (tb ? p.peer_v : p.peer_u) + (size_t)row * 2048 + lane * 32;
@@ -331,7 +332,7 @@
 
 __device__ __forceinline__ void transpose_job(const float* src, bf16_t* dst, int K, int N, int batch, char* smem, int bid, int nb) {
   float* s = (float*)smem;
-  const int tid = threadIdx.x;
+  const int tid = tid_local();
   const int tK = K >> 6, tN = N >> 6, per = tK * tN, total = batch * per;
   for (int item = bid; item < total; item += nb) {
     const int b = item / per, rem = item % per, tk = rem / tN, tn = rem % tN;
@@ -355,7 +356,7 @@
 }
 
 __device__ __forceinline__ void ph_small_convert(const P& p, int bid, int nb) {
-  const int gt = bid * 256 + threadIdx.x, gs = nb * 256;
+  const int gt = bid * 256 + tid_local(), gs = nb * 256;
   for (int i = gt; i < 2 * 16 * 128 * 128; i += gs) {
     const int k = i & 127, n = (i >> 7) & 127, hh = (i >> 14) & 15, dir = i >> 18;
     const int wc = n >> 6, ni = (n >> 4) & 3, l = n & 15;
@@ -370,7 +371,7 @@
 
 __device__ __forceinline__ void ph_norm(const float* srcx, const float* srcc, int nrows, const float* gnorm, const float* modx,
                         const float* modc, int shIdx, int scIdx, bf16_t* dst, int bid, int nb) {
-  const int lane = threadIdx.x & 63, w = threadIdx.x >> 6;
+  const int lane = tid_local() & 63, w = tid_local() >> 6;
   for (int row = bid * 4 + w; row < nrows; row += nb * 4) {
     const float* s = row < TX ? srcx + (size_t)row * DM : srcc + (size_t)(row - TX) * DM;
     const float* md = row < TX ? modx : modc;
@@ -444,7 +445,7 @@
   bf16_t* UP = (bf16_t*)(smem + 34816);
   bf16_t* CP = (bf16_t*)(smem + 51712);
   float* red = (float*)(smem + 59904);
-  const int tid = threadIdx.x, lane = tid & 63, w = tid >> 6;
+  const int tid = tid_local(), lane = tid & 63, w = tid >> 6;
   for (int n = 0; n < 2; ++n) {
     const bf16_t* ff = p.FILT + (size_t)(n * 1024 + ch) * TS + toff;
     const bf16_t* fb = p.FILT + (size_t)(2048 + n * 1024 + ch) * TS + toff;
@@ -633,7 +634,7 @@
 __device__ __forceinline__ void gmlp_item(const P& p, char* smem, int n, int h) {
   bf16_t* Bt = (bf16_t*)smem;
   float* rs = (float*)(smem + 34816);
-  const int tid = threadIdx.x, lane = tid & 63, w = tid >> 6;
+  const int tid = tid_local(), lane = tid & 63, w = tid >> 6;
   const float* VG = p.PROJT + (size_t)4096 * TS + n * 128;
   {
     const int c8 = tid >> 5, q4 = (tid & 31) * 4;
@@ -711,7 +712,8 @@
                        dst[o + 4] = bflo(q.z); dst[o + 5] = bfhi(q.z); dst[o + 6] = bflo(q.w); dst[o + 7] = bfhi(q.w);
 template <int LAST>
 __device__ __forceinline__ void ph_peer(const P& p, int layer, int ntok, char* smem, int bid, int nb) {
-  const int tid = threadIdx.x, lane = tid & 63, w = tid >> 6;
+  const int tid = tid_local();
+  const int lane = tid & 63, w = tid >> 6;
   int* sExp = (int*)smem + w * 32;
   float* sGate = (float*)(smem + 512) + w * 32;
   uint32_t* LL = (uint32_t*)(smem + 1024) + w * 128;
@@ -722,6 +724,18 @@
   const float* SUl = p.SU + layer * 16384;
   const float* SVl = p.SV + layer * 16384;
   const bf16_t* HP = LAST ? p.ABUF1 : p.ABUF0;
+  int pi_ = 0, pj_ = 0;
+  {
+    int rem = lane;
+    bool found = false;
+#pragma unroll
+    for (int ii = 0; ii < 16; ++ii) {
+      const int nn = 16 / (ii + 1);
+      if (!found && rem < nn) { pi_ = ii; pj_ = rem; found = true; }
+      if (!found) rem -= nn;
+    }
+  }
+  const bool pvalid_ = lane < 50;
   float scv[8];
   if (bid < ntok) {
     const float* sp = p.SC + (size_t)bid * DM + w * 512 + lane;
@@ -760,17 +774,21 @@
         if (q0) Ls[r0 & 15] = key[g][0];
         if (q1) Ls[r1 & 15] = key[g][1];
       }
-      const int ci_ = lane >> 2, jb = (lane & 3) * 4;
-      uint32_t pk[2][4], cpre[2];
+      {
+        uint32_t* Lg = LL + (lane >> 5) * 48 + ((lane >> 4) & 1) * 16;
+        const uint32_t my = Lg[lane & 15];
+        int rk = 0;
+#pragma unroll
+        for (int k = 0; k < 16; ++k) rk += (Lg[k] > my) ? 1 : 0;
+        Lg[rk] = my;
+      }
+      uint32_t pk[2], cpre[2];
       int cneed[2];
 #pragma unroll
       for (int hh = 0; hh < 2; ++hh) {
-        const float s0 = funkey((LL[hh * 48 + ci_] >> 7) << 14);
-#pragma unroll
-        for (int jj = 0; jj < 4; ++jj) {
-          const float s1 = funkey((LL[hh * 48 + 16 + jb + jj] >> 7) << 14);
-          pk[hh][jj] = (((fkey(s0 + s1) + 0x2000u) >> 14) << 8) | (uint32_t)(ci_ * 16 + jb + jj);
-        }
+        const float s0 = funkey((LL[hh * 48 + pi_] >> 7) << 14);
+        const float s1 = funkey((LL[hh * 48 + 16 + pj_] >> 7) << 14);
+        pk[hh] = pvalid_ ? ((((fkey(s0 + s1) + 0x2000u) >> 14) << 8) | (uint32_t)(pi_ * 16 + pj_)) : 0u;
         cpre[hh] = 0u; cneed[hh] = 16;
       }
 #pragma unroll 4
@@ -779,8 +797,7 @@
 #pragma unroll
         for (int hh = 0; hh < 2; ++hh) {
           const uint32_t cand = cpre[hh] | (1u << bit);
-          const int c = __popcll(__ballot((pk[hh][0] & mh) == cand)) + __popcll(__ballot((pk[hh][1] & mh) == cand)) +
-                        __popcll(__ballot((pk[hh][2] & mh) == cand)) + __popcll(__ballot((pk[hh][3] & mh) == cand));
+          const int c = __popcll(__ballot((pk[hh] & mh) == cand));
           const bool ge_ = c >= cneed[hh];
           cpre[hh] = ge_ ? cand : cpre[hh];
           cneed[hh] = ge_ ? cneed[hh] : cneed[hh] - c;
@@ -791,14 +808,11 @@
         uint32_t* L0 = LL + hh * 48;
         uint32_t* L1 = L0 + 16;
         uint32_t* L2 = L0 + 32;
-        int basec = 0;
-#pragma unroll
-        for (int jj = 0; jj < 4; ++jj) {
-          const bool q = pk[hh][jj] >= cpre[hh];
+        {
+          const bool q = pk[hh] >= cpre[hh] && pk[hh] != 0u;
           const unsigned long long bq = __ballot(q);
-          const int r = basec + __builtin_amdgcn_mbcnt_hi((unsigned)(bq >> 32), __builtin_amdgcn_mbcnt_lo((unsigned)bq, 0u));
-          if (q) L2[r & 15] = pk[hh][jj];
-          basec += __popcll(bq);
+          const int r = __builtin_amdgcn_mbcnt_hi((unsigned)(bq >> 32), __builtin_amdgcn_mbcnt_lo((unsigned)bq, 0u));
+          if (q) L2[r & 15] = pk[hh];
         }
         const uint32_t mine = L2[lane & 15];
         const int cidx = (int)(mine & 255u);
@@ -957,7 +971,7 @@
 }
 
 __device__ __forceinline__ void ph_scores(const P& p, int ph, char* smem, int bid, int nb) {
-  const int tid = threadIdx.x, lane = tid & 63, wid = tid >> 6, wr = wid >> 1, wc = wid & 1;
+  const int tid = tid_local(), lane = tid & 63, wid = tid >> 6, wr = wid >> 1, wc = wid & 1;
         const int layer = (ph == 7) ? 0 : 1;
         const int numM = (ph == 7) ? 66 : 64;
         bf16_t* sA = (bf16_t*)smem;
@@ -996,7 +1010,7 @@
 struct XcdBarrier { unsigned* bar; unsigned x; volatile LAS unsigned* st; };
 __device__ __forceinline__ XcdBarrier xcd_barrier_post(unsigned* bar, volatile LAS unsigned* st) {
   XcdBarrier b; b.bar = bar; b.x = xb_xcc_id(); b.st = st;
-  if (threadIdx.x == 0) (void)xb_add(&bar[XB_XCNT(b.x)], 1u);
+  if (tid_local() == 0) (void)xb_add(&bar[XB_XCNT(b.x)], 1u);
   return b;
 }
 __device__ __forceinline__ void xcd_barrier_complete(unsigned* bar, unsigned x, unsigned& nloc, unsigned& nx, unsigned G) {
@@ -1042,18 +1056,17 @@
 __global__ void __launch_bounds__(256, 2) mega(P p, int ph_lo, int ph_hi) {
   __shared__ __attribute__((aligned(16))) char smem[61424];
   const int bid = blockIdx.x, nb = gridDim.x;
-  const int tid = threadIdx.x, lane = tid & 63, wid = tid >> 6;
-  const int wr = wid >> 1, wc = wid & 1;
-  (void)wr; (void)wc; (void)lane;
+  const int tid0 = tid_local();
+#define PH_IDS int tid = tid_local(); const int lane = tid & 63, wid = tid >> 6, wr = wid >> 1, wc = wid & 1; (void)lane; (void)wr; (void)wc;
   if constexpr (COOP) { if (ph_hi < 0) cg::this_grid().sync(); }
   __shared__ uint4 xb_words;
   XcdBarrier xb;
   xb.bar = p.BAR; xb.x = 0u; xb.st = (volatile LAS unsigned*)&xb_words;
   if constexpr (COOP) {
-    if (tid == 0) { xb.st[0] = 0u; xb.st[1] = 0u; }
+    if (tid0 == 0) { xb.st[0] = 0u; xb.st[1] = 0u; }
     __syncthreads();
     xb = xcd_barrier_post(p.BAR, (volatile LAS unsigned*)&xb_words);
-    if (tid == 0) {
+    if (tid0 == 0) {
       unsigned nloc = 1u, nx = 1u;
       xcd_barrier_complete(p.BAR, xb.x, nloc, nx, (unsigned)nb);
       xb.st[0] = nloc; xb.st[1] = nx;
@@ -1063,6 +1076,7 @@
   {
     {
       if (PHON(0) && ph_lo <= 0 && 0 < ph_hi) { const int ph = 0; (void)ph;
+        PH_IDS
         for (int rep_ = 0; rep_ < REP_P0; ++rep_) {
         ph_ada(p, smem, bid, nb, 0);
         ph_h2(p, smem, bid, nb);
@@ -1072,9 +1086,10 @@
         transpose_job(p.peer_q, p.WT_PQ, 2048, 2048, 1, smem, bid, nb);
         ph_small_convert(p, bid, nb);
         }
-        if constexpr (COOP) if (ph + 1 < ph_hi) xcd_barrier_impl(xb.bar, xb.x, xb.st, tid, (unsigned)nb);
+        if constexpr (COOP) if (ph + 1 < ph_hi) xcd_barrier_impl(xb.bar, xb.x, xb.st, (int)tid_local(), (unsigned)nb);
       }
       if (PHON(1) && ph_lo <= 1 && 1 < ph_hi) { const int ph = 1; (void)ph;
+        PH_IDS
         for (int rep_ = 0; rep_ < REP_GEMM; ++rep_) {
         ph_norm(p.x, p.ctx, TS, p.norm_mix, p.MOD, p.MOD + 12288, 0, 1, p.ABUF0, bid, nb);
         gemm_phase(p.H2B, 64, p.W3T, 64, TS, 4096, 64, smem, bid, nb, [&](int row0, int col, f32x4 v) {
@@ -1089,9 +1104,10 @@
           *(u32x2*)(p.FILT + (size_t)col * TS + row0) = mk2(pack2(o[0], o[1]), pack2(o[2], o[3]));
         });
         }
-        if constexpr (COOP) if (ph + 1 < ph_hi) xcd_barrier_impl(xb.bar, xb.x, xb.st, tid, (unsigned)nb);
+        if constexpr (COOP) if (ph + 1 < ph_hi) xcd_barrier_impl(xb.bar, xb.x, xb.st, (int)tid_local(), (unsigned)nb);
       }
       if (PHON(2) && ph_lo <= 2 && 2 < ph_hi) { const int ph = 2; (void)ph;
+        PH_IDS
         for (int rep_ = 0; rep_ < REP_GEMM; ++rep_) {
         gemm_phase(p.ABUF0, DM, p.WT_EVIN, DM, TS, 5120, DM, smem, bid, nb, [&](int row0, int col, f32x4 v) {
           float4 o;
@@ -1100,9 +1116,10 @@
           *(float4*)(p.PROJT + (size_t)col * TS + row0) = o;
         });
         }
-        if constexpr (COOP) if (ph + 1 < ph_hi) xcd_barrier_impl(xb.bar, xb.x, xb.st, tid, (unsigned)nb);
+        if constexpr (COOP) if (ph + 1 < ph_hi) xcd_barrier_impl(xb.bar, xb.x, xb.st, (int)tid_local(), (unsigned)nb);
       }
       if (PHON(3) && ph_lo <= 3 && 3 < ph_hi) { const int ph = 3; (void)ph;
+        PH_IDS
         for (int rep_ = 0; rep_ < REP_P3; ++rep_) {
         const bool conv_first = ((bid / (nb >> 1)) & 1) != 0;
 #define LATE_PREP() { ph_tables(p, bid, nb); __syncthreads(); ph_ada(p, smem, bid, nb, 1); \
@@ -1118,9 +1135,10 @@
         }
         if (!conv_first) LATE_PREP()
         }
-        if constexpr (COOP) if (ph + 1 < ph_hi) xcd_barrier_impl(xb.bar, xb.x, xb.st, tid, (unsigned)nb);
+        if constexpr (COOP) if (ph + 1 < ph_hi) xcd_barrier_impl(xb.bar, xb.x, xb.st, (int)tid_local(), (unsigned)nb);
       }
       if (PHON(4) && ph_lo <= 4 && 4 < ph_hi) { const int ph = 4; (void)ph;
+        PH_IDS
         for (int rep_ = 0; rep_ < REP_GEMM; ++rep_) {
         gemm_phase(p.ABUF1, DM, p.WT_EVOUT, DM, TS, DM, DM, smem, bid, nb, [&](int row0, int col, f32x4 v) {
 #pragma unroll
@@ -1132,38 +1150,43 @@
           }
         });
         }
-        if constexpr (COOP) if (ph + 1 < ph_hi) xcd_barrier_impl(xb.bar, xb.x, xb.st, tid, (unsigned)nb);
+        if constexpr (COOP) if (ph + 1 < ph_hi) xcd_barrier_impl(xb.bar, xb.x, xb.st, (int)tid_local(), (unsigned)nb);
       }
       if (PHON(5) && ph_lo <= 5 && 5 < ph_hi) { const int ph = 5; (void)ph;
+        PH_IDS
         ph_norm(p.XA, p.XA + (size_t)TX * DM, TS, p.norm_ffn, p.MOD, p.MOD + 12288, 3, 4, p.ABUF0, bid, nb);
-        if constexpr (COOP) if (ph + 1 < ph_hi) xcd_barrier_impl(xb.bar, xb.x, xb.st, tid, (unsigned)nb);
+        if constexpr (COOP) if (ph + 1 < ph_hi) xcd_barrier_impl(xb.bar, xb.x, xb.st, (int)tid_local(), (unsigned)nb);
       }
       if (PHON(6) && ph_lo <= 6 && 6 < ph_hi) { const int ph = 6; (void)ph;
+        PH_IDS
         for (int rep_ = 0; rep_ < REP_GEMM; ++rep_) {
         gemm_phase(p.ABUF0, DM, p.WT_PQ, DM, TS, DM, DM, smem, bid, nb, [&](int row0, int col, f32x4 v) {
 #pragma unroll
           for (int j = 0; j < 4; ++j) p.QB[(size_t)(row0 + j) * DM + col] = f2bf(v[j]);
         });
         }
-        if constexpr (COOP) if (ph + 1 < ph_hi) xcd_barrier_impl(xb.bar, xb.x, xb.st, tid, (unsigned)nb);
+        if constexpr (COOP) if (ph + 1 < ph_hi) xcd_barrier_impl(xb.bar, xb.x, xb.st, (int)tid_local(), (unsigned)nb);
       }
       if (PHON(7) && ph_lo <= 7 && 7 < ph_hi) { const int ph = 7; ph_scores(p, 7, smem, bid, nb);
-        if constexpr (COOP) if (ph + 1 < ph_hi) xcd_barrier_impl(xb.bar, xb.x, xb.st, tid, (unsigned)nb);
+        if constexpr (COOP) if (ph + 1 < ph_hi) xcd_barrier_impl(xb.bar, xb.x, xb.st, (int)tid_local(), (unsigned)nb);
       }
       if (PHON(8) && ph_lo <= 8 && 8 < ph_hi) { const int ph = 8; (void)ph;
+        PH_IDS
         ph_peer<0>(p, 0, TS, smem, bid, nb);
-        if constexpr (COOP) if (ph + 1 < ph_hi) xcd_barrier_impl(xb.bar, xb.x, xb.st, tid, (unsigned)nb);
+        if constexpr (COOP) if (ph + 1 < ph_hi) xcd_barrier_impl(xb.bar, xb.x, xb.st, (int)tid_local(), (unsigned)nb);
       }
       if (PHON(9) && ph_lo <= 9 && 9 < ph_hi) { const int ph = 9; (void)ph;
+        PH_IDS
         for (int rep_ = 0; rep_ < REP_GEMM; ++rep_) {
         gemm_phase(p.ABUF1, DM, p.WT_ODIN, DM, TS, 3072, DM, smem, bid, nb, [&](int row0, int col, f32x4 v) {
 #pragma unroll
           for (int j = 0; j < 4; ++j) p.PROJ1[(size_t)(row0 + j) * 3072 + col] = (col < 1024) ? gelu_f(v[j]) : v[j];
         });
         }
-        if constexpr (COOP) if (ph + 1 < ph_hi) xcd_barrier_impl(xb.bar, xb.x, xb.st, tid, (unsigned)nb);
+        if constexpr (COOP) if (ph + 1 < ph_hi) xcd_barrier_impl(xb.bar, xb.x, xb.st, (int)tid_local(), (unsigned)nb);
       }
       if (PHON(10) && ph_lo <= 10 && 10 < ph_hi) { const int ph = 10; (void)ph;
+        PH_IDS
         for (int rep_ = 0; rep_ < REP_L1S; ++rep_) {
         for (int idx = bid * 256 + tid; idx < TS * 256; idx += nb * 256) {
           const int t = idx >> 8, c4 = (idx & 255) * 4;
@@ -1196,9 +1219,10 @@
           *(u32x2*)(p.PD + (size_t)t * 1024 + c4) = mk2(pack2(s.x * inv - x0.x, s.y * inv - x0.y), pack2(s.z * inv - x0.z, s.w * inv - x0.w));
         }
         }
-        if constexpr (COOP) if (ph + 1 < ph_hi) xcd_barrier_impl(xb.bar, xb.x, xb.st, tid, (unsigned)nb);
+        if constexpr (COOP) if (ph + 1 < ph_hi) xcd_barrier_impl(xb.bar, xb.x, xb.st, (int)tid_local(), (unsigned)nb);
       }
       if (PHON(11) && ph_lo <= 11 && 11 < ph_hi) { const int ph = 11; (void)ph;
+        PH_IDS
         for (int rep_ = 0; rep_ < REP_L1S; ++rep_) {
         bf16_t* sA = (bf16_t*)smem;
         bf16_t* sB = sA + 128 * LDS_S;
@@ -1244,9 +1268,10 @@
           }
         }
         }
-        if constexpr (COOP) if (ph + 1 < ph_hi) xcd_barrier_impl(xb.bar, xb.x, xb.st, tid, (unsigned)nb);
+        if constexpr (COOP) if (ph + 1 < ph_hi) xcd_barrier_impl(xb.bar, xb.x, xb.st, (int)tid_local(), (unsigned)nb);
       }
       if (PHON(12) && ph_lo <= 12 && 12 < ph_hi) { const int ph = 12; (void)ph;
+        PH_IDS
         for (int rep_ = 0; rep_ < REP_L1S; ++rep_) {
         for (int item = bid; item < 2 * 132 * 4; item += nb) {
           const int dir = item / 528, rem = item % 528, k = rem >> 2, c = (rem & 3) * 256 + tid;
@@ -1262,9 +1287,10 @@
           p.AGG[(size_t)(dir * 132 + k) * 1024 + c] = make_float2(Pp, H);
         }
         }
-        if constexpr (COOP) if (ph + 1 < ph_hi) xcd_barrier_impl(xb.bar, xb.x, xb.st, tid, (unsigned)nb);
+        if constexpr (COOP) if (ph + 1 < ph_hi) xcd_barrier_impl(xb.bar, xb.x, xb.st, (int)tid_local(), (unsigned)nb);
       }
       if (PHON(13) && ph_lo <= 13 && 13 < ph_hi) { const int ph = 13; (void)ph;
+        PH_IDS
         for (int rep_ = 0; rep_ < REP_L1S; ++rep_) {
         float* hf = (float*)smem;
         for (int item = bid; item < 1024; item += nb) {
@@ -1301,9 +1327,10 @@
           __syncthreads();
         }
         }
-        if constexpr (COOP) if (ph + 1 < ph_hi) xcd_barrier_impl(xb.bar, xb.x, xb.st, tid, (unsigned)nb);
+        if constexpr (COOP) if (ph + 1 < ph_hi) xcd_barrier_impl(xb.bar, xb.x, xb.st, (int)tid_local(), (unsigned)nb);
       }
       if (PHON(14) && ph_lo <= 14 && 14 < ph_hi) { const int ph = 14; (void)ph;
+        PH_IDS
         gemm_phase(p.ABUF0, DM, p.WT_ODOUT, DM, TX, DM, DM, smem, bid, nb, [&](int row0, int col, f32x4 v) {
           const float g = p.MOD[(size_t)2 * 12288 + 2 * DM + col];
 #pragma unroll
@@ -1312,29 +1339,32 @@
             *d = *d + g * v[j];
           }
         });
-        if constexpr (COOP) if (ph + 1 < ph_hi) xcd_barrier_impl(xb.bar, xb.x, xb.st, tid, (unsigned)nb);
+        if constexpr (COOP) if (ph + 1 < ph_hi) xcd_barrier_impl(xb.bar, xb.x, xb.st, (int)tid_local(), (unsigned)nb);
       }
       if (PHON(15) && ph_lo <= 15 && 15 < ph_hi) { const int ph = 15; (void)ph;
+        PH_IDS
         ph_norm(p.XA, p.XA + (size_t)TX * DM, TX, p.norm_ffn + DM, p.MOD + 2 * 12288, p.MOD + 3 * 12288, 3, 4, p.ABUF1, bid, nb);
-        if constexpr (COOP) if (ph + 1 < ph_hi) xcd_barrier_impl(xb.bar, xb.x, xb.st, tid, (unsigned)nb);
+        if constexpr (COOP) if (ph + 1 < ph_hi) xcd_barrier_impl(xb.bar, xb.x, xb.st, (int)tid_local(), (unsigned)nb);
       }
       if (PHON(16) && ph_lo <= 16 && 16 < ph_hi) { const int ph = 16; (void)ph;
+        PH_IDS
         for (int rep_ = 0; rep_ < REP_GEMM; ++rep_) {
         gemm_phase(p.ABUF1, DM, p.WT_PQ + (size_t)DM * DM, DM, TX, DM, DM, smem, bid, nb, [&](int row0, int col, f32x4 v) {
 #pragma unroll
           for (int j = 0; j < 4; ++j) p.QB[(size_t)(row0 + j) * DM + col] = f2bf(v[j]);
         });
         }
-        if constexpr (COOP) if (ph + 1 < ph_hi) xcd_barrier_impl(xb.bar, xb.x, xb.st, tid, (unsigned)nb);
+        if constexpr (COOP) if (ph + 1 < ph_hi) xcd_barrier_impl(xb.bar, xb.x, xb.st, (int)tid_local(), (unsigned)nb);
       }
       if (PHON(7) && ph_lo <= 17 && 17 < ph_hi) { const int ph = 17; ph_scores(p, 17, smem, bid, nb);
-        if constexpr (COOP) if (ph + 1 < ph_hi) xcd_barrier_impl(xb.bar, xb.x, xb.st, tid, (unsigned)nb);
+        if constexpr (COOP) if (ph + 1 < ph_hi) xcd_barrier_impl(xb.bar, xb.x, xb.st, (int)tid_local(), (unsigned)nb);
       }
       if (PHON(18) && ph_lo <= 18 && 18 < ph_hi) { const int ph = 18; (void)ph;
+        PH_IDS
         for (int rep_ = 0; rep_ < REP_P18; ++rep_) {
         ph_peer<1>(p, 1, TX, smem, bid, nb);
         }
-        if constexpr (COOP) if (ph + 1 < ph_hi) xcd_barrier_impl(xb.bar, xb.x, xb.st, tid, (unsigned)nb);
+        if constexpr (COOP) if (ph + 1 < ph_hi) xcd_barrier_impl(xb.bar, xb.x, xb.st, (int)tid_local(), (unsigned)nb);
       }
     }
   }
```
